# Kernel optimization log

Measured on AMD Instinct MI355X. Metric: run time of the kernel, lower is better.

## Reference

```python
"""Hybrid autoregressive decoder trunk with parallel gated token mixers (Griffin-style merge).

Each of DEPTH layers computes
  x <- x + 1/2 * SwiGLU(RMSNorm(x))                        (macaron half-step FFN #1)
  h  = RMSNorm(x);  z = h @ w_in                           (one combined input projection)
  z columns -> differential attention | mLSTM | stick-breaking attention | DSA sparse attention | 4 branch gates
  x <- x + (sum_b sigmoid(gate_b) * (o_b @ w_branch_b)) @ w_out
  x <- x + 1/2 * SwiGLU(RMSNorm(x))                        (macaron half-step FFN #2)
All mixers are causal. Inputs: x (BATCH, SEQ, D_MODEL) float32, positions (BATCH, SEQ) int32,
per-layer parameters stacked on a leading DEPTH axis. Output: (BATCH, SEQ, D_MODEL).
"""
import math
import jax, jax.numpy as jnp
from jax import lax

D_MODEL = 1024
BATCH = 8
SEQ = 4096
DEPTH = 2

HEAD_DIM = 64
ROPE_THETA = 500000.0
ROPE_FRAC = 4
QBLK = 128
EPS = 1e-6

DIFF_HEADS = 4
DIFF_DC = HEAD_DIM // 2
DIFF_DV = HEAD_DIM
MLSTM_HEADS = 4
MLSTM_DQK = HEAD_DIM
MLSTM_DV = HEAD_DIM
MLSTM_CHUNK = 64
CONV_W = 4
SB_HEADS = 4
SB_D = HEAD_DIM
DSA_HEADS = 4
DSA_D = HEAD_DIM
IDX_HEADS = 8
IDX_D = 32
DSA_TOPK_MAX = 256
N_BRANCH = 4
BRANCH_W = 4 * HEAD_DIM
D_FF = 2816

IN_COLS = (
    ("diff_q", DIFF_HEADS * 2 * DIFF_DC),
    ("diff_k", DIFF_HEADS * 2 * DIFF_DC),
    ("diff_v", DIFF_HEADS * DIFF_DV),
    ("ml_qk", 2 * MLSTM_HEADS * MLSTM_DQK),
    ("ml_v", MLSTM_HEADS * MLSTM_DV),
    ("ml_i", MLSTM_HEADS),
    ("ml_f", MLSTM_HEADS),
    ("ml_o", MLSTM_HEADS * MLSTM_DV),
    ("sb_q", SB_HEADS * SB_D),
    ("sb_k", SB_HEADS * SB_D),
    ("sb_v", SB_HEADS * SB_D),
    ("dsa_q", DSA_HEADS * DSA_D),
    ("dsa_k", DSA_D),
    ("dsa_v", DSA_D),
    ("idx_q", IDX_HEADS * IDX_D),
    ("idx_k", IDX_D),
    ("idx_w", IDX_HEADS),
    ("gates", N_BRANCH * D_MODEL),
)
N_IN = sum(w for _, w in IN_COLS)


def rmsnorm(x, g):
    xf = x.astype(jnp.float32)
    y = xf * lax.rsqrt(jnp.mean(xf * xf, axis=-1, keepdims=True) + EPS)
    return (y * g.astype(jnp.float32)).astype(x.dtype)


def rope(x, pos, rot_dim):
    half = rot_dim // 2
    inv = ROPE_THETA ** (-jnp.arange(half, dtype=jnp.float32) / half)
    ang = pos.astype(jnp.float32)[..., None] * inv
    ang = ang.reshape(ang.shape[:2] + (1,) * (x.ndim - 3) + (half,))
    cos, sin = jnp.cos(ang).astype(x.dtype), jnp.sin(ang).astype(x.dtype)
    x1, x2, rest = x[..., :half], x[..., half:rot_dim], x[..., rot_dim:]
    return jnp.concatenate([x1 * cos - x2 * sin, x1 * sin + x2 * cos, rest], axis=-1)


def split_cols(z):
    out, off = {}, 0
    for name, w in IN_COLS:
        out[name] = z[..., off:off + w]
        off += w
    return out


def causal_mask(q0, q1, strict):
    qpos = jnp.arange(q0, q1)[:, None]
    kpos = jnp.arange(q1)[None, :]
    return (kpos < qpos) if strict else (kpos <= qpos)


def sweep(block_fn, seq):
    return jnp.concatenate([block_fn(q0, q0 + QBLK) for q0 in range(0, seq, QBLK)], axis=1)


def swiglu(h, w_gu, w_down):
    g, u = jnp.split(h @ w_gu, 2, axis=-1)
    return (jax.nn.silu(g) * u) @ w_down


def causal_conv(x, w, b):
    y = lax.conv_general_dilated(x, w[:, None, :].astype(x.dtype), window_strides=(1,),
                                 padding=[(CONV_W - 1, 0)],
                                 dimension_numbers=("NWC", "WIO", "NWC"),
                                 feature_group_count=x.shape[-1])
    return y + b


def diff_attention(c, pos, qk_g, lam_p, head_g, layer_idx):
    B, S, _ = c["diff_q"].shape
    q = c["diff_q"].reshape(B, S, DIFF_HEADS, 2, DIFF_DC)
    k = c["diff_k"].reshape(B, S, DIFF_HEADS, 2, DIFF_DC)
    v = c["diff_v"].reshape(B, S, DIFF_HEADS, DIFF_DV)
    q = rope(rmsnorm(q, qk_g[0]), pos, DIFF_DC // ROPE_FRAC)
    k = rope(rmsnorm(k, qk_g[1]), pos, DIFF_DC // ROPE_FRAC)
    lam_init = 0.8 - 0.6 * math.exp(-0.3 * layer_idx)
    lp = lam_p.astype(jnp.float32)
    lam = jnp.exp(jnp.sum(lp[0] * lp[1])) - jnp.exp(jnp.sum(lp[2] * lp[3])) + lam_init
    scale = DIFF_DC ** -0.5

    def block(q0, q1):
        s = jnp.einsum("bqhcd,bkhcd->bhcqk", q[:, q0:q1], k[:, :q1]).astype(jnp.float32) * scale
        p = jax.nn.softmax(jnp.where(causal_mask(q0, q1, False), s, -jnp.inf), axis=-1)
        a = p[:, :, 0] - lam * p[:, :, 1]
        return jnp.einsum("bhqk,bkhd->bqhd", a.astype(v.dtype), v[:, :q1])

    o = rmsnorm(sweep(block, S), head_g) * (1.0 - lam_init)
    return o.reshape(B, S, DIFF_HEADS * DIFF_DV)


def mlstm_chunkwise(q, k, v, ig, lf):
    B, S, H, DK = q.shape
    DV = v.shape[-1]
    L = MLSTM_CHUNK
    NC = S // L

    def chunks(a):
        a = a.reshape((B, NC, L, H) + a.shape[3:])
        return jnp.moveaxis(a, (1, 3), (0, 2))

    tri = jnp.tril(jnp.ones((L, L), dtype=bool))

    def step(carry, inp):
        C, n, m = carry
        qb, kb, vb, ib, fb = inp
        b = jnp.cumsum(fb, axis=-1)
        dl = jnp.where(tri, b[..., :, None] - b[..., None, :] + ib[..., None, :], -jnp.inf)
        inter = b + m[..., None]
        mt = jnp.maximum(inter, jnp.max(dl, axis=-1))
        dw = jnp.exp(dl - mt[..., None])
        iw = jnp.exp(inter - mt)
        s = jnp.einsum("bhtd,bhsd->bhts", qb, kb) * dw
        num = iw[..., None] * jnp.einsum("bhtd,bhde->bhte", qb, C) + jnp.einsum("bhts,bhse->bhte", s, vb)
        den = iw * jnp.einsum("bhtd,bhd->bht", qb, n) + jnp.sum(s, axis=-1)
        h = num / jnp.maximum(jnp.abs(den), jnp.exp(-mt))[..., None]
        bl = b[..., -1]
        g = bl[..., None] - b + ib
        m_new = jnp.maximum(bl + m, jnp.max(g, axis=-1))
        decay = jnp.exp(bl + m - m_new)
        wk = jnp.exp(g - m_new[..., None])
        C = decay[..., None, None] * C + jnp.einsum("bhs,bhsd,bhse->bhde", wk, kb, vb)
        n = decay[..., None] * n + jnp.einsum("bhs,bhsd->bhd", wk, kb)
        return (C, n, m_new), h

    f32 = jnp.float32
    init = (jnp.zeros((B, H, DK, DV), f32), jnp.zeros((B, H, DK), f32), jnp.zeros((B, H), f32))
    _, hs = lax.scan(step, init, (chunks(q.astype(f32)), chunks(k.astype(f32)), chunks(v.astype(f32)),
                                  chunks(ig), chunks(lf)))
    return jnp.moveaxis(hs, (0, 2), (1, 3)).reshape(B, S, H, DV)


def mlstm(c, conv_w, conv_b, gate_b, head_g):
    B, S, _ = c["ml_v"].shape
    qk = jax.nn.silu(causal_conv(c["ml_qk"], conv_w, conv_b))
    q, k = jnp.split(qk, 2, axis=-1)
    q = q.reshape(B, S, MLSTM_HEADS, MLSTM_DQK) * (MLSTM_DQK ** -0.5)
    k = k.reshape(B, S, MLSTM_HEADS, MLSTM_DQK)
    v = c["ml_v"].reshape(B, S, MLSTM_HEADS, MLSTM_DV)
    gb = gate_b.astype(jnp.float32)
    ig = c["ml_i"].astype(jnp.float32) + gb[0]
    lf = jax.nn.log_sigmoid(c["ml_f"].astype(jnp.float32) + gb[1])
    h = mlstm_chunkwise(q, k, v, ig, lf).astype(c["ml_v"].dtype)
    o = jax.nn.sigmoid(c["ml_o"]).reshape(B, S, MLSTM_HEADS, MLSTM_DV)
    return (o * rmsnorm(h, head_g)).reshape(B, S, MLSTM_HEADS * MLSTM_DV)


def stick_breaking(c):
    B, S, _ = c["sb_q"].shape
    q = c["sb_q"].reshape(B, S, SB_HEADS, SB_D)
    k = c["sb_k"].reshape(B, S, SB_HEADS, SB_D)
    v = c["sb_v"].reshape(B, S, SB_HEADS, SB_D)
    scale = SB_D ** -0.5

    def block(q0, q1):
        z = jnp.einsum("bqhd,bkhd->bhqk", q[:, q0:q1], k[:, :q1]).astype(jnp.float32) * scale
        mask = causal_mask(q0, q1, True)
        log_1m = jnp.where(mask, jax.nn.log_sigmoid(-z), 0.0)
        after = lax.cumsum(log_1m, axis=3, reverse=True) - log_1m
        a = jnp.where(mask, jnp.exp(jax.nn.log_sigmoid(z) + after), 0.0)
        return jnp.einsum("bhqk,bkhd->bqhd", a.astype(v.dtype), v[:, :q1])

    return sweep(block, S).reshape(B, S, SB_HEADS * SB_D)


def dsa(c, pos, qk_g):
    B, S, _ = c["dsa_q"].shape
    q = rope(rmsnorm(c["dsa_q"].reshape(B, S, DSA_HEADS, DSA_D), qk_g[0]), pos, DSA_D // ROPE_FRAC)
    k = rope(rmsnorm(c["dsa_k"], qk_g[1]), pos, DSA_D // ROPE_FRAC)
    v = c["dsa_v"]
    qi = rope(c["idx_q"].reshape(B, S, IDX_HEADS, IDX_D), pos, IDX_D // ROPE_FRAC)
    ki = rope(c["idx_k"], pos, IDX_D // ROPE_FRAC)
    wi = c["idx_w"]
    topk = min(DSA_TOPK_MAX, S // 4)
    scale = DSA_D ** -0.5
    gather = jax.vmap(lambda a, i: a[i])

    def block(q0, q1):
        qpos = jnp.arange(q0, q1)
        r = jax.nn.relu(jnp.einsum("bqhd,bkd->bqhk", qi[:, q0:q1], ki[:, :q1]).astype(jnp.float32))
        score = jnp.einsum("bqh,bqhk->bqk", wi[:, q0:q1].astype(jnp.float32), r)
        score = jnp.where(jnp.arange(q1)[None, None, :] <= qpos[None, :, None], score, -jnp.inf)
        _, sel = lax.top_k(score, min(topk, q1))
        valid = sel <= qpos[None, :, None]
        ks, vs = gather(k, sel), gather(v, sel)
        s = jnp.einsum("bqhd,bqnd->bhqn", q[:, q0:q1], ks).astype(jnp.float32) * scale
        p = jax.nn.softmax(jnp.where(valid[:, None], s, -jnp.inf), axis=-1)
        return jnp.einsum("bhqn,bqnd->bqhd", p.astype(v.dtype), vs)

    return sweep(block, S).reshape(B, S, DSA_HEADS * DSA_D)


def setup_inputs(seed: int = 0) -> dict:
    key = jax.random.key(seed)
    ks = jax.random.split(key, 24)
    nrm = lambda k, shape, s: jax.random.normal(k, shape, jnp.float32) * s
    gain = lambda k, shape: 1.0 + 0.01 * jax.random.normal(k, shape, jnp.float32)
    ml_w = 2 * MLSTM_HEADS * MLSTM_DQK
    i_bias = nrm(ks[10], (DEPTH, MLSTM_HEADS), 0.1)
    f_bias = jnp.linspace(3.0, 6.0, MLSTM_HEADS)[None, :] + nrm(ks[11], (DEPTH, MLSTM_HEADS), 0.1)
    positions = (jnp.arange(SEQ, dtype=jnp.int32)[None, :]
                 + jax.random.randint(ks[1], (BATCH, 1), 0, 1024, dtype=jnp.int32))
    return {
        "x": nrm(ks[0], (BATCH, SEQ, D_MODEL), 1.0),
        "positions": positions,
        "ffn1_norm": gain(ks[2], (DEPTH, D_MODEL)),
        "ffn1_w_gu": nrm(ks[3], (DEPTH, D_MODEL, 2 * D_FF), D_MODEL ** -0.5),
        "ffn1_w_down": nrm(ks[4], (DEPTH, D_FF, D_MODEL), D_FF ** -0.5),
        "mix_norm": gain(ks[5], (DEPTH, D_MODEL)),
        "w_in": nrm(ks[6], (DEPTH, D_MODEL, N_IN), D_MODEL ** -0.5),
        "diff_qk_norm": gain(ks[7], (DEPTH, 2, DIFF_DC)),
        "diff_lambda": nrm(ks[8], (DEPTH, 4, DIFF_DC), 0.1),
        "diff_head_norm": gain(ks[9], (DEPTH, DIFF_DV)),
        "ml_conv_w": nrm(ks[12], (DEPTH, CONV_W, ml_w), CONV_W ** -0.5),
        "ml_conv_b": nrm(ks[13], (DEPTH, ml_w), 0.01),
        "ml_gate_bias": jnp.stack([i_bias, f_bias], axis=1),
        "ml_head_norm": gain(ks[14], (DEPTH, MLSTM_DV)),
        "dsa_qk_norm": gain(ks[15], (DEPTH, 2, DSA_D)),
        "w_branch": nrm(ks[16], (DEPTH, N_BRANCH, BRANCH_W, D_MODEL), BRANCH_W ** -0.5),
        "w_out": nrm(ks[17], (DEPTH, D_MODEL, D_MODEL), D_MODEL ** -0.5),
        "ffn2_norm": gain(ks[18], (DEPTH, D_MODEL)),
        "ffn2_w_gu": nrm(ks[19], (DEPTH, D_MODEL, 2 * D_FF), D_MODEL ** -0.5),
        "ffn2_w_down": nrm(ks[20], (DEPTH, D_FF, D_MODEL), D_FF ** -0.5),
    }


def reference(x, positions, ffn1_norm, ffn1_w_gu, ffn1_w_down, mix_norm, w_in, diff_qk_norm,
              diff_lambda, diff_head_norm, ml_conv_w, ml_conv_b, ml_gate_bias, ml_head_norm,
              dsa_qk_norm, w_branch, w_out, ffn2_norm, ffn2_w_gu, ffn2_w_down):
    B, S, _ = x.shape
    for l in range(DEPTH):
        x = x + 0.5 * swiglu(rmsnorm(x, ffn1_norm[l]), ffn1_w_gu[l], ffn1_w_down[l])
        h = rmsnorm(x, mix_norm[l])
        c = split_cols(h @ w_in[l])
        outs = (
            diff_attention(c, positions, diff_qk_norm[l], diff_lambda[l], diff_head_norm[l], l),
            mlstm(c, ml_conv_w[l], ml_conv_b[l], ml_gate_bias[l], ml_head_norm[l]),
            stick_breaking(c),
            dsa(c, positions, dsa_qk_norm[l]),
        )
        gates = jax.nn.sigmoid(c["gates"]).reshape(B, S, N_BRANCH, D_MODEL)
        y = gates[:, :, 0] * (outs[0] @ w_branch[l, 0])
        for bi in range(1, N_BRANCH):
            y = y + gates[:, :, bi] * (outs[bi] @ w_branch[l, bi])
        x = x + y @ w_out[l]
        x = x + 0.5 * swiglu(rmsnorm(x, ffn2_norm[l]), ffn2_w_gu[l], ffn2_w_down[l])
    return x
```

## Files before the change

kernel.hip:

```cpp
#include <hip/hip_runtime.h>
#include <hip/hip_cooperative_groups.h>
#include <cstdio>
#include <cstdint>
namespace cg = cooperative_groups;
#ifndef PROBE_DUP
#define PROBE_DUP 0
#endif
namespace pg8 {
#define PG8_LAS __attribute__((address_space(3)))
typedef unsigned short bf16_t;
typedef short bf16x8 __attribute__((ext_vector_type(8)));
typedef float f32x4 __attribute__((ext_vector_type(4)));
typedef unsigned u32x4 __attribute__((ext_vector_type(4)));
constexpr int BM = 256, BK = 64, HALF = 128, HTB = HALF * BK * 2  , STAGE_BYTES = 8 * HTB, NXCD = 8, WGM = 8;

__host__ __device__ __forceinline__ int lds_byte(int r, int c) { const int st = (r >> 4) * 2 + (c >> 5), rr = r & 15, cc = c & 31, ob = rr * 64 + cc * 2; return st * 1024 + (ob ^ (((ob >> 9) & 1) << 5)); }
__host__ __device__ __forceinline__ void stage_rc(int b, int& R, int& C) { const int st = b / 1024, sb = b % 1024, swz = sb ^ (((sb >> 9) & 1) << 5); R = (st >> 1) * 16 + swz / 64; C = (st & 1) * 32 + (swz % 64) / 2; }
__host__ __device__ __forceinline__ int perm32(int rho) { const int n = rho >> 4, i = rho & 15; return 8 * (i >> 2) + 4 * n + (i & 3); }

struct Unit { int pm, pn; };
struct Gemm { const bf16_t* A; const bf16_t* Bt; int M, N, K; };

struct StaticOrder {
    int nM, nN, nwg, G, c;
    __host__ __device__ void init(int M, int N, int G_, int c_) { nM = M / BM; nN = N / BM; nwg = nM * nN; G = G_; c = c_; }
    __host__ __device__ bool next(int i, Unit& u) const {
        const long L = (long)i * G + c; if (L >= nwg) return false;
        int wgid = (int)L; { const int q = nwg / NXCD, r = nwg % NXCD, xcd = wgid % NXCD, off = wgid / NXCD; wgid = (xcd < r ? xcd * (q + 1) : r * (q + 1) + (xcd - r) * q) + off; }
        const int nig = WGM * nN, gid = wgid / nig, fm = gid * WGM, gsz = (nM - fm) < WGM ? (nM - fm) : WGM;
        u.pm = fm + ((wgid % nig) % gsz); u.pn = (wgid % nig) / gsz; return true;
    }
    __device__ __forceinline__ void a_ready(const Unit&) const {}
    __device__ __forceinline__ void done(const Unit&) const {}
};

__device__ __forceinline__ unsigned cvt_pk_bf16(float lo, float hi) { unsigned r; asm volatile("v_cvt_pk_bf16_f32 %0, %1, %2" : "=v"(r) : "v"(lo), "v"(hi)); return r; }
template <class Epi, class Sched, bool ALIGN_EPI = false, bool SP2 = false>
__device__ __forceinline__ void gemm_phase(PG8_LAS unsigned char* lds, const Gemm g, const Sched& S, const Epi& E, const int wave_in) {
    unsigned z_ = 0u; asm volatile("" : "+v"(z_)); int w_ = wave_in; asm volatile("" : "+s"(w_));
    const int tid_ = w_ * 64 + (int)__builtin_amdgcn_mbcnt_hi(~0u, __builtin_amdgcn_mbcnt_lo(~0u, z_));
    const int tid = tid_, wid = __builtin_amdgcn_readfirstlane(tid >> 6), lane = tid & 63, wr = wid >> 2, wc = wid & 3, fr = lane & 15, fq = lane >> 4;
    const int K = g.K, nt = K / BK;
    unsigned voffA[2], voffB[2];
#pragma unroll
    for (int i = 0; i < 2; ++i) { int R, C; stage_rc(tid * 16 + i * 8192, R, C); const int Rb = Epi::PERM ? ((R & ~31) + perm32(R & 31)) : R;
        voffA[i] = (unsigned)(R * K + C) * 2u; voffB[i] = (unsigned)(Rb * K + C) * 2u; }
    const size_t kstep = (size_t)(BK * 2);
    const size_t hstep = (size_t)HALF * K * 2;
    const size_t tstep = 2 * hstep;
    const unsigned ldsw = (unsigned)wid * 1024u;
    const int aoff = lds_byte(wr * 64 + fr, fq * 8), boff = lds_byte(wc * 32 + fr, fq * 8);
#define PG8_SA(b, h) (((b) * 2 + (h)) * HTB)
#define PG8_SB(b, h) ((4 + (b) * 2 + (h)) * HTB)
#define PG8_STAGE(bufoff, gbase, voff) do { _Pragma("unroll") for (int _i = 0; _i < 2; ++_i) \
        __builtin_amdgcn_global_load_lds((const unsigned*)((const char*)(gbase) + (voff)[_i]), (PG8_LAS unsigned*)(lds + (bufoff) + ldsw + _i * 8192), 16, 0, 0); } while (0)
#define PG8_LDA(dst, b, h) do { _Pragma("unroll") for (int m = 0; m < 4; ++m) _Pragma("unroll") for (int k = 0; k < 2; ++k) dst[m][k] = *(const PG8_LAS bf16x8*)(lds + PG8_SA(b, h) + aoff + m * 2048 + k * 1024); } while (0)
#define PG8_LDB(dst, b, h) do { _Pragma("unroll") for (int n = 0; n < 2; ++n) _Pragma("unroll") for (int k = 0; k < 2; ++k) dst[n][k] = *(const PG8_LAS bf16x8*)(lds + PG8_SB(b, h) + boff + n * 2048 + k * 1024); } while (0)
#define PG8_MMA(ai, bj, At, Bt) do { __builtin_amdgcn_s_setprio(1); _Pragma("unroll") for (int m = 0; m < 4; ++m) _Pragma("unroll") for (int n = 0; n < 2; ++n) _Pragma("unroll") for (int k = 0; k < 2; ++k) \
        acc[ai][bj][m][n] = __builtin_amdgcn_mfma_f32_16x16x32_bf16(Bt[n][k], At[m][k], acc[ai][bj][m][n], 0, 0, 0); __builtin_amdgcn_s_setprio(0); } while (0)
#define PG8_WAIT_V(n) asm volatile("s_waitcnt vmcnt(" #n ")" ::: "memory")
#define PG8_WAIT_L(n) asm volatile("s_waitcnt lgkmcnt(" #n ")" ::: "memory")
#define PG8_BAR __builtin_amdgcn_s_barrier()
#define PG8_SCHED __builtin_amdgcn_sched_barrier(0)
    Unit cur, nxt; int ui = 0;
    if (!S.next(0, cur)) return;
    f32x4 acc[2][2][4][2];
#pragma unroll
    for (int a = 0; a < 2; ++a)
#pragma unroll
        for (int b = 0; b < 2; ++b)
#pragma unroll
            for (int m = 0; m < 4; ++m)
#pragma unroll
                for (int n = 0; n < 2; ++n) acc[a][b][m][n] = (f32x4){0.f, 0.f, 0.f, 0.f};
    bf16x8 At[4][2], B0[2][2], B1[2][2];
    const char* cA = (const char*)g.A + (size_t)cur.pm * tstep; const char* cB = (const char*)g.Bt + (size_t)cur.pn * tstep;
    S.a_ready(cur);
    if constexpr (SP2) {
        PG8_STAGE(PG8_SB(0, 0), cB, voffB); PG8_STAGE(PG8_SB(0, 1), cB + hstep, voffB); PG8_STAGE(PG8_SA(0, 0), cA, voffA); PG8_STAGE(PG8_SA(0, 1), cA + hstep, voffA);
        if (wr == 1) PG8_BAR;
        PG8_WAIT_V(2); PG8_BAR;
        PG8_STAGE(PG8_SB(1, 0), cB + kstep, voffB); PG8_STAGE(PG8_SA(1, 0), cA + kstep, voffA); PG8_STAGE(PG8_SB(1, 1), cB + hstep + kstep, voffB);
        PG8_WAIT_V(6); PG8_BAR;
    } else {
        PG8_STAGE(PG8_SB(0, 0), cB, voffB); PG8_STAGE(PG8_SA(0, 0), cA, voffA); PG8_STAGE(PG8_SB(0, 1), cB + hstep, voffB); PG8_STAGE(PG8_SA(0, 1), cA + hstep, voffA);
        if (wr == 1) PG8_BAR;
        PG8_WAIT_V(4); PG8_BAR;
        PG8_STAGE(PG8_SB(1, 0), cB + kstep, voffB); PG8_STAGE(PG8_SA(1, 0), cA + kstep, voffA); PG8_STAGE(PG8_SB(1, 1), cB + hstep + kstep, voffB);
        PG8_WAIT_V(6); PG8_BAR;
    }
    for (;;) {
        const bool has_next = S.next(ui + 1, nxt);
        const char* nA = has_next ? (const char*)g.A + (size_t)nxt.pm * tstep : cA; const char* nB = has_next ? (const char*)g.Bt + (size_t)nxt.pn * tstep : cB;
        for (int t = 0; t < nt; t += 2) {
            const bool last = (t == nt - 2);
            const char* a1 = cA + (size_t)(t + 1) * kstep;
            const char* a2 = last ? nA : cA + (size_t)(t + 2) * kstep; const char* b2 = last ? nB : cB + (size_t)(t + 2) * kstep;
            const char* a3 = a2 + kstep; const char* b3 = b2 + kstep;
            if (last && has_next) S.a_ready(nxt);
            if constexpr (SP2) {
            PG8_LDB(B0, 0, 0); PG8_LDB(B1, 0, 1); PG8_SCHED; PG8_LDA(At, 0, 0); PG8_STAGE(PG8_SA(1, 1), a1 + hstep, voffA);
            PG8_WAIT_V(8); PG8_WAIT_L(0); PG8_BAR; PG8_MMA(0, 0, At, B0); PG8_MMA(0, 1, At, B1); PG8_BAR; PG8_SCHED;
            PG8_LDA(At, 0, 1); PG8_STAGE(PG8_SB(0, 0), b2, voffB); PG8_STAGE(PG8_SB(0, 1), b2 + hstep, voffB); PG8_STAGE(PG8_SA(0, 0), a2, voffA);
            PG8_WAIT_V(8); PG8_WAIT_L(0); PG8_BAR; PG8_MMA(1, 0, At, B0); PG8_MMA(1, 1, At, B1); PG8_BAR; PG8_SCHED;
            PG8_LDB(B0, 1, 0); PG8_LDB(B1, 1, 1); PG8_SCHED; PG8_LDA(At, 1, 0); PG8_STAGE(PG8_SA(0, 1), a2 + hstep, voffA);
            PG8_WAIT_V(8); PG8_WAIT_L(0); PG8_BAR; PG8_MMA(0, 0, At, B0); PG8_MMA(0, 1, At, B1); PG8_BAR; PG8_SCHED;
            PG8_LDA(At, 1, 1); PG8_STAGE(PG8_SB(1, 0), b3, voffB); PG8_STAGE(PG8_SB(1, 1), b3 + hstep, voffB); PG8_STAGE(PG8_SA(1, 0), a3, voffA);
            PG8_WAIT_V(8); PG8_WAIT_L(0); PG8_BAR; PG8_MMA(1, 0, At, B0); PG8_MMA(1, 1, At, B1); PG8_BAR; PG8_SCHED;
            } else {
            PG8_LDB(B0, 0, 0); PG8_SCHED; PG8_LDA(At, 0, 0); PG8_STAGE(PG8_SA(1, 1), a1 + hstep, voffA);
            PG8_WAIT_L(8); PG8_BAR; PG8_WAIT_L(0); PG8_MMA(0, 0, At, B0); PG8_BAR; PG8_SCHED;
            PG8_LDB(B1, 0, 1); PG8_STAGE(PG8_SB(0, 0), b2, voffB);
            PG8_BAR; PG8_WAIT_L(0); PG8_MMA(0, 1, At, B1); PG8_BAR;
            PG8_LDA(At, 0, 1); PG8_STAGE(PG8_SA(0, 0), a2, voffA);
            PG8_BAR; PG8_WAIT_L(0); PG8_MMA(1, 0, At, B0); PG8_BAR; PG8_SCHED;
            PG8_STAGE(PG8_SB(0, 1), b2 + hstep, voffB);
            PG8_WAIT_V(6); PG8_BAR; PG8_MMA(1, 1, At, B1); PG8_BAR;
            PG8_LDB(B0, 1, 0); PG8_SCHED; PG8_LDA(At, 1, 0); PG8_STAGE(PG8_SA(0, 1), a2 + hstep, voffA);
            PG8_WAIT_L(8); PG8_BAR; PG8_WAIT_L(0); PG8_MMA(0, 0, At, B0); PG8_BAR; PG8_SCHED;
            PG8_LDB(B1, 1, 1); PG8_STAGE(PG8_SB(1, 0), b3, voffB);
            PG8_BAR; PG8_WAIT_L(0); PG8_MMA(0, 1, At, B1); PG8_BAR;
            PG8_LDA(At, 1, 1); PG8_STAGE(PG8_SA(1, 0), a3, voffA);
            PG8_BAR; PG8_WAIT_L(0); PG8_MMA(1, 0, At, B0); PG8_BAR; PG8_SCHED;
            PG8_STAGE(PG8_SB(1, 1), b3 + hstep, voffB);
            PG8_WAIT_V(6); PG8_BAR; PG8_MMA(1, 1, At, B1); PG8_BAR;
            }
        }
        if constexpr (ALIGN_EPI) { if (wr == 0) PG8_BAR; }
        if constexpr (!Epi::AFTER_DRAIN) { E(acc, cur, wr, wc, fr, fq); S.done(cur); }
        if (!has_next) break;
#pragma unroll
        for (int a = 0; a < 2; ++a)
#pragma unroll
            for (int b = 0; b < 2; ++b)
#pragma unroll
                for (int m = 0; m < 4; ++m)
#pragma unroll
                    for (int n = 0; n < 2; ++n) acc[a][b][m][n] = (f32x4){0.f, 0.f, 0.f, 0.f};
        cur = nxt; cA = nA; cB = nB; ++ui;
        if constexpr (ALIGN_EPI) { if (wr == 1) PG8_BAR; }
    }
    PG8_WAIT_V(0);
    if constexpr (!ALIGN_EPI) { if (wr == 0) PG8_BAR; }
    PG8_BAR;
    if constexpr (Epi::AFTER_DRAIN) { E.fused(acc, cur, wr, wc, fr, fq, lds, wid, lane); S.done(cur); }
#undef PG8_SA
#undef PG8_SB
#undef PG8_STAGE
#undef PG8_LDA
#undef PG8_LDB
#undef PG8_MMA
#undef PG8_WAIT_V
#undef PG8_WAIT_L
#undef PG8_BAR
#undef PG8_SCHED
}
}
#define LAS __attribute__((address_space(3)))
typedef unsigned short bf16;
typedef float f32x4 __attribute__((ext_vector_type(4)));
typedef float f32x16 __attribute__((ext_vector_type(16)));
typedef unsigned u32x4 __attribute__((ext_vector_type(4)));
typedef unsigned u32x2 __attribute__((ext_vector_type(2)));
typedef short s16x8 __attribute__((ext_vector_type(8)));

constexpr int NB = 8, SEQ = 4096, T = NB * SEQ, D = 1024, FF = 2816, DEPTH = 2, NIN = 7344, ZP = 3072, ZSP = 256;
constexpr int NTHR = 512, NWAVES = 8;
constexpr int LDS_BYTES = 147456;
constexpr float EPS = 1e-6f;

constexpr size_t MiB = (size_t)1 << 20;
constexpr size_t WS_CTL = 0;
constexpr size_t WS_W = 1 * MiB, WL_STRIDE = 52 * MiB;
constexpr size_t WL_GU1 = 0, WL_D1 = 11534336, WL_INA = 17301504, WL_G = 24117248, WL_BR = 32505856, WL_OUT = 34603008, WL_GU2 = 36700160, WL_D2 = 48234496;
constexpr size_t WS_HN = 106 * MiB, WS_BIG = 170 * MiB, WS_ZS = 362 * MiB, WS_O = 394 * MiB, WS_IK = 458 * MiB, WS_END = 460 * MiB;
constexpr size_t OB_STRIDE = (size_t)T * 256 * 2;

struct Params {
    const float* x; const int* pos;
    const float *ffn1_norm, *ffn1_gu, *ffn1_down, *mix_norm, *w_in, *diff_qk_norm, *diff_lambda, *diff_head_norm, *ml_conv_w, *ml_conv_b, *ml_gate_bias, *ml_head_norm,
        *dsa_qk_norm, *w_branch, *w_out, *ffn2_norm, *ffn2_gu, *ffn2_down;
    float* out; unsigned char* ws;
};

__device__ __forceinline__ unsigned f2bf(float f) { unsigned u = __float_as_uint(f); return (u + 0x7fffu + ((u >> 16) & 1u)) >> 16; }
__device__ __forceinline__ unsigned pk2(float lo, float hi) { return f2bf(lo) | (f2bf(hi) << 16); }
__device__ __forceinline__ float bflo(unsigned w) { return __uint_as_float(w << 16); }
__device__ __forceinline__ float bfhi(unsigned w) { return __uint_as_float(w & 0xffff0000u); }
__device__ __forceinline__ float wave_sum(float v) {
#pragma unroll
    for (int o = 1; o < 64; o <<= 1) v += __shfl_xor(v, o);
    return v;
}
__device__ __forceinline__ float wave_max(float v) {
#pragma unroll
    for (int o = 1; o < 64; o <<= 1) v = fmaxf(v, __shfl_xor(v, o));
    return v;
}
__device__ __forceinline__ int lane_fresh() { unsigned z = 0u; asm volatile("" : "+v"(z)); return (int)__builtin_amdgcn_mbcnt_hi(~0u, __builtin_amdgcn_mbcnt_lo(~0u, z)); }
__device__ __forceinline__ int tid_fresh(int wv) { int w = wv; asm volatile("" : "+s"(w)); return w * 64 + lane_fresh(); }
#define LDS_WAIT() asm volatile("s_waitcnt lgkmcnt(0)" ::: "memory")
__device__ __forceinline__ float sigmoidf_(float x) { return 1.f / (1.f + __expf(-x)); }

struct EpiSwiglu {
    static constexpr bool PERM = true, AFTER_DRAIN = false;
    bf16* O;
    __device__ __forceinline__ void operator()(const f32x4 (&acc)[2][2][4][2], const pg8::Unit& u, int wr, int wc, int fr_in, int fq_in) const {
        const int ln_ = lane_fresh(); const int fr = ln_ & 15, fq = ln_ >> 4; (void)fr_in; (void)fq_in;
        const int row0 = u.pm * 256 + wr * 64 + fr, col0 = u.pn * 128 + wc * 32 + 8 * fq;
#pragma unroll
        for (int ai = 0; ai < 2; ++ai)
#pragma unroll
            for (int m = 0; m < 4; ++m) {
                bf16* rowp = O + (size_t)(row0 + ai * 128 + m * 16) * FF + col0;
                float r[8];
#pragma unroll
                for (int n = 0; n < 2; ++n)
#pragma unroll
                    for (int j = 0; j < 4; ++j) { const float g = acc[ai][0][m][n][j], uu = acc[ai][1][m][n][j]; r[4 * n + j] = g * sigmoidf_(g) * uu; }
                u32x4 w; w.x = pk2(r[0], r[1]); w.y = pk2(r[2], r[3]); w.z = pk2(r[4], r[5]); w.w = pk2(r[6], r[7]);
                *(u32x4*)rowp = w;
            }
    }
};
struct EpiResid {
    static constexpr bool PERM = true, AFTER_DRAIN = false;
    const float* base; float* out; float scale;
    __device__ __forceinline__ void operator()(const f32x4 (&acc)[2][2][4][2], const pg8::Unit& u, int wr, int wc, int fr_in, int fq_in) const {
        const int ln_ = lane_fresh(); const int fr = ln_ & 15, fq = ln_ >> 4; (void)fr_in; (void)fq_in;
        const int row0 = u.pm * 256 + wr * 64 + fr, col0 = u.pn * 256 + wc * 32 + 8 * fq;
#pragma unroll
        for (int ai = 0; ai < 2; ++ai)
#pragma unroll
            for (int m = 0; m < 4; ++m) {
                const size_t ro = (size_t)(row0 + ai * 128 + m * 16) * D + col0;
#pragma unroll
                for (int bj = 0; bj < 2; ++bj)
#pragma unroll
                    for (int n = 0; n < 2; ++n) { const f32x4 b = *(const f32x4*)(base + ro + bj * 128 + 4 * n); *(f32x4*)(out + ro + bj * 128 + 4 * n) = b + acc[ai][bj][m][n] * scale; }
            }
    }
};
struct EpiZ {
    static constexpr bool PERM = true, AFTER_DRAIN = false;
    bf16* Z; float* ZS;
    __device__ __forceinline__ void operator()(const f32x4 (&acc)[2][2][4][2], const pg8::Unit& u, int wr, int wc, int fr_in, int fq_in) const {
        const int ln_ = lane_fresh(); const int fr = ln_ & 15, fq = ln_ >> 4; (void)fr_in; (void)fq_in;
        const int row0 = u.pm * 256 + wr * 64 + fr, cw = wc * 32 + 8 * fq;
        if (u.pn < 12) {
#pragma unroll
            for (int ai = 0; ai < 2; ++ai)
#pragma unroll
                for (int m = 0; m < 4; ++m) {
                    bf16* rowp = Z + (size_t)(row0 + ai * 128 + m * 16) * ZP + u.pn * 256 + cw;
#pragma unroll
                    for (int bj = 0; bj < 2; ++bj) { const f32x4 v0 = acc[ai][bj][m][0], v1 = acc[ai][bj][m][1];
                        u32x4 w; w.x = pk2(v0[0], v0[1]); w.y = pk2(v0[2], v0[3]); w.z = pk2(v1[0], v1[1]); w.w = pk2(v1[2], v1[3]);
                        *(u32x4*)(rowp + bj * 128) = w; }
                }
        } else {
#pragma unroll
            for (int ai = 0; ai < 2; ++ai)
#pragma unroll
                for (int m = 0; m < 4; ++m) {
                    float* rowp = ZS + (size_t)(row0 + ai * 128 + m * 16) * ZSP + cw;
#pragma unroll
                    for (int bj = 0; bj < 2; ++bj)
#pragma unroll
                        for (int n = 0; n < 2; ++n) *(f32x4*)(rowp + bj * 128 + 4 * n) = acc[ai][bj][m][n];
                }
        }
    }
};
struct EpiSig {
    static constexpr bool PERM = true, AFTER_DRAIN = false;
    bf16* SG;
    __device__ __forceinline__ void operator()(const f32x4 (&acc)[2][2][4][2], const pg8::Unit& u, int wr, int wc, int fr_in, int fq_in) const {
        const int ln_ = lane_fresh(); const int fr = ln_ & 15, fq = ln_ >> 4; (void)fr_in; (void)fq_in;
        const int row0 = u.pm * 256 + wr * 64 + fr, col0 = u.pn * 256 + wc * 32 + 8 * fq;
#pragma unroll
        for (int ai = 0; ai < 2; ++ai)
#pragma unroll
            for (int m = 0; m < 4; ++m) {
                bf16* rowp = SG + (size_t)(row0 + ai * 128 + m * 16) * D + col0;
#pragma unroll
                for (int bj = 0; bj < 2; ++bj) { const f32x4 v0 = acc[ai][bj][m][0], v1 = acc[ai][bj][m][1];
                    u32x4 w; w.x = pk2(sigmoidf_(v0[0]), sigmoidf_(v0[1])); w.y = pk2(sigmoidf_(v0[2]), sigmoidf_(v0[3]));
                    w.z = pk2(sigmoidf_(v1[0]), sigmoidf_(v1[1])); w.w = pk2(sigmoidf_(v1[2]), sigmoidf_(v1[3]));
                    *(u32x4*)(rowp + bj * 128) = w; }
            }
    }
};
struct EpiGate {
    static constexpr bool PERM = true, AFTER_DRAIN = false;
    const bf16* SG; float* YF; bf16* YB; int mode;
    __device__ __forceinline__ void operator()(const f32x4 (&acc)[2][2][4][2], const pg8::Unit& u, int wr, int wc, int fr_in, int fq_in) const {
        const int ln_ = lane_fresh(); const int fr = ln_ & 15, fq = ln_ >> 4; (void)fr_in; (void)fq_in;
        const int row0 = u.pm * 256 + wr * 64 + fr, col0 = u.pn * 256 + wc * 32 + 8 * fq;
#pragma unroll
        for (int ai = 0; ai < 2; ++ai)
#pragma unroll
            for (int m = 0; m < 4; ++m) {
                const size_t ro = (size_t)(row0 + ai * 128 + m * 16) * D + col0;
#pragma unroll
                for (int bj = 0; bj < 2; ++bj) {
                    const u32x4 sg = *(const u32x4*)(SG + ro + bj * 128);
                    f32x4 g0 = (f32x4){bflo(sg.x), bfhi(sg.x), bflo(sg.y), bfhi(sg.y)}, g1 = (f32x4){bflo(sg.z), bfhi(sg.z), bflo(sg.w), bfhi(sg.w)};
                    f32x4 v0 = g0 * acc[ai][bj][m][0], v1 = g1 * acc[ai][bj][m][1];
                    float* yp = YF + ro + bj * 128;
                    if (mode != 0) { v0 = v0 + *(const f32x4*)yp; v1 = v1 + *(const f32x4*)(yp + 4); }
                    if (mode != 2) { *(f32x4*)yp = v0; *(f32x4*)(yp + 4) = v1; }
                    else { u32x4 w; w.x = pk2(v0[0], v0[1]); w.y = pk2(v0[2], v0[3]); w.z = pk2(v1[0], v1[1]); w.w = pk2(v1[2], v1[3]); *(u32x4*)(YB + ro + bj * 128) = w; }
                }
            }
    }
};

template <class Epi>
__device__ __forceinline__ void run_gemm(LAS unsigned char* lds, const bf16* A, const bf16* Bt, int M, int N, int K, const Epi& E, int wv) {
    pg8::Gemm g{A, Bt, M, N, K}; pg8::StaticOrder S; S.init(M, N, (int)gridDim.x, (int)blockIdx.x);
    pg8::gemm_phase<Epi, pg8::StaticOrder, true, true>((PG8_LAS unsigned char*)lds, g, S, E, wv);
}

__device__ __forceinline__ void tr_item(const float* W, int K, int srcN, int c0, int nv, bf16* WT, int r0, int k0, LAS float* scr, int lane) {
    const int c = lane & 31;
#pragma unroll 8
    for (int i = 0; i < 32; ++i) { const int kk = 2 * i + (lane >> 5); scr[kk * 33 + c] = (c < nv) ? W[(size_t)(k0 + kk) * srcN + c0 + c] : 0.f; }
    LDS_WAIT();
    const int c8 = lane & 7;
#pragma unroll
    for (int j = 0; j < 4; ++j) { const int n = (lane >> 3) + 8 * j; const LAS float* s = scr + (8 * c8) * 33 + n;
        u32x4 o; o.x = pk2(s[0 * 33], s[1 * 33]); o.y = pk2(s[2 * 33], s[3 * 33]); o.z = pk2(s[4 * 33], s[5 * 33]); o.w = pk2(s[6 * 33], s[7 * 33]);
        if (n < nv) *(u32x4*)(WT + (size_t)(r0 + n) * K + k0 + 8 * c8) = o; }
    LDS_WAIT();
}
struct SegRun { int base, gw, ngw, lane; LAS float* scr; };
__device__ __forceinline__ void run_seg(SegRun& R, const float* W, int K, int srcN, int c0, int ncols, bf16* WT, int r0) {
    const int nblk = (ncols + 31) >> 5, nitems = (K >> 6) * nblk;
    int first = (R.gw - (R.base % R.ngw) + R.ngw) % R.ngw;
    for (int it = first; it < nitems; it += R.ngw) { const int kb = it / nblk, nb = it - kb * nblk; const int nv = min(32, ncols - nb * 32);
        tr_item(W, K, srcN, c0 + nb * 32, nv, WT, r0 + nb * 32, kb * 64, R.scr, R.lane); }
    R.base += nitems;
}
__device__ __forceinline__ void convert_weights(const Params& p, int l, SegRun& R) {
    unsigned char* wl = p.ws + WS_W + (size_t)l * WL_STRIDE;
    for (int f = 0; f < 2; ++f) {
        const float* gu = (f ? p.ffn2_gu : p.ffn1_gu) + (size_t)l * D * 2 * FF; bf16* gut = (bf16*)(wl + (f ? WL_GU2 : WL_GU1));
        for (int sg = 0; sg < 44; ++sg) run_seg(R, gu, D, 2 * FF, sg * 128, 128, gut, (sg % 22) * 256 + (sg / 22) * 128);
        const float* dn = (f ? p.ffn2_down : p.ffn1_down) + (size_t)l * FF * D; bf16* dnt = (bf16*)(wl + (f ? WL_D2 : WL_D1));
        run_seg(R, dn, FF, D, 0, D, dnt, 0);
    }
    const float* wi = p.w_in + (size_t)l * D * NIN; bf16* ina = (bf16*)(wl + WL_INA);
    run_seg(R, wi, D, NIN, 0, 768, ina, 0);
    run_seg(R, wi, D, NIN, 768, 512, ina, 768);
    run_seg(R, wi, D, NIN, 1280, 256, ina, 1280);
    run_seg(R, wi, D, NIN, 1544, 256, ina, 1536);
    run_seg(R, wi, D, NIN, 1800, 768, ina, 1792);
    run_seg(R, wi, D, NIN, 2568, 256, ina, 2560);
    run_seg(R, wi, D, NIN, 2952, 256, ina, 2816);
    run_seg(R, wi, D, NIN, 2824, 128, ina, 3072);
    run_seg(R, wi, D, NIN, 3208, 40, ina, 3200);
    run_seg(R, wi, D, NIN, 1536, 8, ina, 3240);
    run_seg(R, wi, D, NIN, 3248, 4096, (bf16*)(wl + WL_G), 0);
    for (int b = 0; b < 4; ++b) run_seg(R, p.w_branch + ((size_t)l * 4 + b) * 256 * D, 256, D, 0, D, (bf16*)(wl + WL_BR) + (size_t)b * D * 256, 0);
    run_seg(R, p.w_out + (size_t)l * D * D, D, D, 0, D, (bf16*)(wl + WL_OUT), 0);
    for (int i = R.gw * 64 + R.lane; i < 80 * 128; i += R.ngw * 64) *((u32x4*)(ina + (size_t)3248 * D) + i) = (u32x4){0u, 0u, 0u, 0u};
}

__device__ __forceinline__ void rms_rows(const float* X, const float* g, bf16* HN, int gw, int ngw, int lane) {
    f32x4 gv[4];
#pragma unroll
    for (int j = 0; j < 4; ++j) gv[j] = ((const f32x4*)g)[lane + 64 * j];
    for (int m = gw; m < T; m += ngw) {
        const f32x4* xr = (const f32x4*)(X + (size_t)m * D) + lane;
        f32x4 v[4]; float s = 0.f;
#pragma unroll
        for (int j = 0; j < 4; ++j) { v[j] = xr[64 * j]; s += (v[j].x * v[j].x + v[j].y * v[j].y) + (v[j].z * v[j].z + v[j].w * v[j].w); }
        const float r = 1.f / sqrtf(wave_sum(s) * (1.f / D) + EPS);
        unsigned long long* o8 = (unsigned long long*)(HN + (size_t)m * D) + lane;
#pragma unroll
        for (int j = 0; j < 4; ++j) { const f32x4 y = v[j] * r * gv[j]; o8[64 * j] = (unsigned long long)pk2(y.x, y.y) | ((unsigned long long)pk2(y.z, y.w) << 32); }
    }
}

__device__ __forceinline__ void sincos_red(float ang, float& sn, float& cs) {
    const float n = rintf(ang * 0.15915494309189535f);
    float r = fmaf(-n, 6.28125f, ang); r = fmaf(-n, 0.0019353071795864769f, r);
    sn = __sinf(r); cs = __cosf(r);
}
template <int HALF>
__device__ __forceinline__ void rope4(float (&v)[4], int sl, float pos) {
    constexpr int LH = HALF / 4;
    float pv[4];
#pragma unroll
    for (int j = 0; j < 4; ++j) pv[j] = __shfl_xor(v[j], LH);
    if (sl < 2 * LH) {
        const bool first = sl < LH; const int i0 = (sl & (LH - 1)) * 4;
#pragma unroll
        for (int j = 0; j < 4; ++j) {
            constexpr float I4[4] = {1.0f, 0.03760603070259094f, 0.0014142135623842478f, 5.318296098266728e-05f};
            constexpr float I8[8] = {1.0f, 0.1939227432012558f, 0.03760603070259094f, 0.007292664609849453f, 0.0014142135623842478f, 0.00027424818836152554f, 5.318296098266728e-05f, 1.0313386155758053e-05f};
            const float inv = (HALF == 4) ? I4[j] : (i0 ? I8[4 + j] : I8[j]);
            float sn, cs; sincos_red(pos * inv, sn, cs);
            v[j] = first ? (v[j] * cs - pv[j] * sn) : (pv[j] * sn + v[j] * cs);
        }
    }
}
__device__ __forceinline__ void prep_phase(const Params& p, int l, int gw, int ngw, int lane) {
    bf16* Z = (bf16*)(p.ws + WS_BIG); float* ZS = (float*)(p.ws + WS_ZS); bf16* IK = (bf16*)(p.ws + WS_IK);
    const float* dg = p.diff_qk_norm + l * 64; const float* sg = p.dsa_qk_norm + l * 128;
    for (int tok = gw; tok < T; tok += ngw) {
        const float pos = (float)p.pos[tok];
#pragma unroll
        for (int which = 0; which < 2; ++which) {
            unsigned long long* ptr = (unsigned long long*)(Z + (size_t)tok * ZP + which * 256) + lane;
            const unsigned long long w = *ptr; float v[4] = {bflo((unsigned)w), bfhi((unsigned)w), bflo((unsigned)(w >> 32)), bfhi((unsigned)(w >> 32))};
            float ss = (v[0] * v[0] + v[1] * v[1]) + (v[2] * v[2] + v[3] * v[3]);
            ss += __shfl_xor(ss, 1); ss += __shfl_xor(ss, 2); ss += __shfl_xor(ss, 4);
            const float r = 1.f / sqrtf(ss * (1.f / 32.f) + EPS);
            const f32x4 g = *(const f32x4*)(dg + which * 32 + (lane & 7) * 4);
#pragma unroll
            for (int j = 0; j < 4; ++j) v[j] = v[j] * r * g[j];
            rope4<4>(v, lane & 7, pos);
            if (which == 0) {
#pragma unroll
                for (int j = 0; j < 4; ++j) v[j] *= 0.17677669529663687f;
            }
            *ptr = (unsigned long long)pk2(v[0], v[1]) | ((unsigned long long)pk2(v[2], v[3]) << 32);
        }
        {
            unsigned long long* ptr = (unsigned long long*)(Z + (size_t)tok * ZP + 2560) + lane;
            const unsigned long long w = *ptr; float v[4] = {bflo((unsigned)w), bfhi((unsigned)w), bflo((unsigned)(w >> 32)), bfhi((unsigned)(w >> 32))};
            float ss = (v[0] * v[0] + v[1] * v[1]) + (v[2] * v[2] + v[3] * v[3]);
            ss += __shfl_xor(ss, 1); ss += __shfl_xor(ss, 2); ss += __shfl_xor(ss, 4); ss += __shfl_xor(ss, 8);
            const float r = 1.f / sqrtf(ss * (1.f / 64.f) + EPS);
            const f32x4 g = *(const f32x4*)(sg + (lane & 15) * 4);
#pragma unroll
            for (int j = 0; j < 4; ++j) v[j] = v[j] * r * g[j];
            rope4<8>(v, lane & 15, pos);
#pragma unroll
            for (int j = 0; j < 4; ++j) v[j] *= 0.125f;
            *ptr = (unsigned long long)pk2(v[0], v[1]) | ((unsigned long long)pk2(v[2], v[3]) << 32);
        }
        {
            unsigned long long* ptr = (unsigned long long*)(Z + (size_t)tok * ZP + 2816) + lane;
            const unsigned long long w = *ptr; float v[4] = {bflo((unsigned)w), bfhi((unsigned)w), bflo((unsigned)(w >> 32)), bfhi((unsigned)(w >> 32))};
            rope4<4>(v, lane & 7, pos);
            *ptr = (unsigned long long)pk2(v[0], v[1]) | ((unsigned long long)pk2(v[2], v[3]) << 32);
        }
        {
            float* ptr = ZS + (size_t)tok * ZSP + (lane & 15) * 4;
            const f32x4 x = *(const f32x4*)ptr; float v[4] = {x[0], x[1], x[2], x[3]};
            float ss = (v[0] * v[0] + v[1] * v[1]) + (v[2] * v[2] + v[3] * v[3]);
            ss += __shfl_xor(ss, 1); ss += __shfl_xor(ss, 2); ss += __shfl_xor(ss, 4); ss += __shfl_xor(ss, 8);
            const float r = 1.f / sqrtf(ss * (1.f / 64.f) + EPS);
            const f32x4 g = *(const f32x4*)(sg + 64 + (lane & 15) * 4);
#pragma unroll
            for (int j = 0; j < 4; ++j) v[j] = v[j] * r * g[j];
            rope4<8>(v, lane & 15, pos);
            if (lane < 16) *(f32x4*)ptr = (f32x4){v[0], v[1], v[2], v[3]};
        }
        {
            const float* ptr = ZS + (size_t)tok * ZSP + 128 + (lane & 7) * 4;
            const f32x4 x = *(const f32x4*)ptr; float v[4] = {x[0], x[1], x[2], x[3]};
            rope4<4>(v, lane & 7, pos);
            if (lane < 8) *((unsigned long long*)(IK + (size_t)tok * 32) + lane) = (unsigned long long)pk2(v[0], v[1]) | ((unsigned long long)pk2(v[2], v[3]) << 32);
        }
    }
}
__device__ __forceinline__ void mlstm_item(const Params& p, int l, int bh, LAS unsigned char* lds, int wv) {
    const int tid = tid_fresh(wv), lane = tid & 63, b = bh >> 2, h = bh & 3;
    const bf16* Z = (const bf16*)(p.ws + WS_BIG); const float* ZS = (const float*)(p.ws + WS_ZS); bf16* O1 = (bf16*)(p.ws + WS_O + OB_STRIDE);
    LAS float* nv = (LAS float*)lds; LAS float* bc = nv + 64; LAS float* igs = bc + 64; LAS float* wks = igs + 64; LAS float* sc = wks + 64;
    LAS float* Qs = sc + 64; LAS float* Ks = Qs + 64 * 65; LAS float* Vs = Ks + 64 * 65; LAS float* Ss = Vs + 64 * 65; LAS float* Cs = Ss + 64 * 65;
    for (int i = tid; i < 64 * 65; i += NTHR) Cs[i] = 0.f;
    if (tid < 64) nv[tid] = 0.f;
    float mcar = 0.f;
    const int r = tid >> 3, sg = tid & 7;
    const int cc0 = sg * 16; const int ch0 = (cc0 < 64) ? (h * 64 + cc0) : (256 + h * 64 + cc0 - 64);
    const float* cw0 = p.ml_conv_w + (size_t)l * 4 * 512; const float* cb0 = p.ml_conv_b + (size_t)l * 512;
    const int zc0 = (cc0 < 64) ? (768 + h * 64 + cc0) : (1024 + h * 64 + cc0 - 64);
    const float gb_i = p.ml_gate_bias[(l * 2 + 0) * 4 + h], gb_f = p.ml_gate_bias[(l * 2 + 1) * 4 + h];
    const float qsc = (cc0 < 64) ? 0.125f : 1.0f;
    __syncthreads();
    for (int c = 0; c < 64; ++c) {
        const int t0 = c * 64; const size_t tok0 = (size_t)b * SEQ + t0;
        const float* cw = cw0; const float* cb = cb0; asm volatile("" : "+s"(cw), "+s"(cb));
        {
            float y[16];
#pragma unroll
            for (int i = 0; i < 16; ++i) y[i] = cb[ch0 + i];
#pragma unroll
            for (int j = 0; j < 4; ++j) {
                const int tt = t0 + r - 3 + j;
                if (tt >= 0) {
                    const u32x4* xp = (const u32x4*)(Z + ((size_t)b * SEQ + tt) * ZP + zc0); const u32x4 x0 = xp[0], x1 = xp[1];
                    const float xv[16] = {bflo(x0.x), bfhi(x0.x), bflo(x0.y), bfhi(x0.y), bflo(x0.z), bfhi(x0.z), bflo(x0.w), bfhi(x0.w),
                                          bflo(x1.x), bfhi(x1.x), bflo(x1.y), bfhi(x1.y), bflo(x1.z), bfhi(x1.z), bflo(x1.w), bfhi(x1.w)};
#pragma unroll
                    for (int i = 0; i < 16; ++i) y[i] = fmaf(cw[j * 512 + ch0 + i], xv[i], y[i]);
                }
            }
            LAS float* dst = (cc0 < 64) ? (Qs + r * 65 + cc0) : (Ks + r * 65 + cc0 - 64);
#pragma unroll
            for (int i = 0; i < 16; ++i) dst[i] = y[i] * sigmoidf_(y[i]) * qsc;
            const u32x4 vv = *(const u32x4*)(Z + (tok0 + r) * ZP + 1280 + h * 64 + sg * 8);
            LAS float* vd = Vs + r * 65 + sg * 8;
            vd[0] = bflo(vv.x); vd[1] = bfhi(vv.x); vd[2] = bflo(vv.y); vd[3] = bfhi(vv.y); vd[4] = bflo(vv.z); vd[5] = bfhi(vv.z); vd[6] = bflo(vv.w); vd[7] = bfhi(vv.w);
        }
        if (tid < 64) {
            const float ig = ZS[(tok0 + tid) * ZSP + 168 + h] + gb_i;
            const float fz = ZS[(tok0 + tid) * ZSP + 172 + h] + gb_f;
            const float lf = fminf(fz, 0.f) - log1pf(__expf(-fabsf(fz)));
            float bsum = lf;
#pragma unroll
            for (int d = 1; d < 64; d <<= 1) { const float n = __shfl_up(bsum, d); if (lane >= d) bsum += n; }
            const float bl = __shfl(bsum, 63);
            const float g = bl - bsum + ig;
            const float mnew = fmaxf(bl + mcar, wave_max(g));
            bc[tid] = bsum; igs[tid] = ig; wks[tid] = __expf(g - mnew);
            if (tid == 0) { sc[0] = mnew; sc[1] = __expf(bl + mcar - mnew); sc[2] = bl; }
        }
        __syncthreads();
        const float bt = bc[r];
        float mx = -INFINITY;
#pragma unroll
        for (int i = 0; i < 8; ++i) { const int s = sg * 8 + i; const float dli = (s <= r) ? (bt - bc[s] + igs[s]) : -INFINITY; mx = fmaxf(mx, dli); }
        mx = fmaxf(mx, __shfl_xor(mx, 1)); mx = fmaxf(mx, __shfl_xor(mx, 2)); mx = fmaxf(mx, __shfl_xor(mx, 4));
        const float inter = bt + mcar; const float mt = fmaxf(inter, mx); const float iw = __expf(inter - mt);
        float ssum = 0.f;
#pragma unroll 1
        for (int i = 0; i < 8; ++i) { const int s = sg * 8 + i; float dot = 0.f;
#pragma unroll 16
            for (int d = 0; d < 64; ++d) dot = fmaf(Qs[r * 65 + d], Ks[s * 65 + d], dot);
            const float dli = (s <= r) ? (bt - bc[s] + igs[s]) : -INFINITY;
            const float sv = dot * __expf(dli - mt); Ss[r * 65 + s] = sv; ssum += sv; }
        ssum += __shfl_xor(ssum, 1); ssum += __shfl_xor(ssum, 2); ssum += __shfl_xor(ssum, 4);
        float qn = 0.f;
#pragma unroll
        for (int d = 0; d < 64; ++d) qn = fmaf(Qs[r * 65 + d], nv[d], qn);
        const float den = iw * qn + ssum;
        __syncthreads();
        {
            float num[8];
#pragma unroll
            for (int i = 0; i < 8; ++i) num[i] = 0.f;
#pragma unroll 8
            for (int d = 0; d < 64; ++d) { const float qd = Qs[r * 65 + d];
#pragma unroll
                for (int i = 0; i < 8; ++i) num[i] = fmaf(qd, Cs[d * 65 + sg * 8 + i], num[i]); }
#pragma unroll
            for (int i = 0; i < 8; ++i) num[i] *= iw;
#pragma unroll 8
            for (int s = 0; s < 64; ++s) { const float sv = Ss[r * 65 + s];
#pragma unroll
                for (int i = 0; i < 8; ++i) num[i] = fmaf(sv, Vs[s * 65 + sg * 8 + i], num[i]); }
            const float dn = 1.f / fmaxf(fabsf(den), __expf(-mt));
            float hs = 0.f;
#pragma unroll
            for (int i = 0; i < 8; ++i) { num[i] *= dn; hs = fmaf(num[i], num[i], hs); }
            hs += __shfl_xor(hs, 1); hs += __shfl_xor(hs, 2); hs += __shfl_xor(hs, 4);
            const float rr = 1.f / sqrtf(hs * (1.f / 64.f) + EPS);
            const u32x4 og = *(const u32x4*)(Z + (tok0 + r) * ZP + 1536 + h * 64 + sg * 8);
            const float ogv[8] = {bflo(og.x), bfhi(og.x), bflo(og.y), bfhi(og.y), bflo(og.z), bfhi(og.z), bflo(og.w), bfhi(og.w)};
            const float* hg = p.ml_head_norm + l * 64 + sg * 8;
            float o[8];
#pragma unroll
            for (int i = 0; i < 8; ++i) o[i] = sigmoidf_(ogv[i]) * (num[i] * rr * hg[i]);
            u32x4 w; w.x = pk2(o[0], o[1]); w.y = pk2(o[2], o[3]); w.z = pk2(o[4], o[5]); w.w = pk2(o[6], o[7]);
            *(u32x4*)(O1 + (tok0 + r) * 256 + h * 64 + sg * 8) = w;
        }
        __syncthreads();
        {
            const float decay = sc[1];
            float cacc[8]; float nacc = 0.f;
#pragma unroll
            for (int i = 0; i < 8; ++i) cacc[i] = 0.f;
#pragma unroll 8
            for (int s = 0; s < 64; ++s) { const float kw = wks[s] * Ks[s * 65 + r]; nacc += kw;
#pragma unroll
                for (int i = 0; i < 8; ++i) cacc[i] = fmaf(kw, Vs[s * 65 + sg * 8 + i], cacc[i]); }
#pragma unroll
            for (int i = 0; i < 8; ++i) Cs[r * 65 + sg * 8 + i] = decay * Cs[r * 65 + sg * 8 + i] + cacc[i];
            if (sg == 0) nv[r] = decay * nv[r] + nacc;
            mcar = sc[0];
        }
        __syncthreads();
    }
}

__device__ __forceinline__ void diff_item(const Params& p, int l, int bh, int qt, LAS unsigned char* lds, int wv) {
    const int tid = tid_fresh(wv), b = bh >> 2, h = bh & 3, q0 = qt * 128;
    const bf16* Z = (const bf16*)(p.ws + WS_BIG); bf16* O0 = (bf16*)(p.ws + WS_O);
    LAS float* Kt = (LAS float*)lds; LAS float* Vt = Kt + 64 * 64;
    const int ql = tid >> 2, part = tid & 3, c = part & 1, dvh = part >> 1, t = q0 + ql; const size_t tok = (size_t)b * SEQ + t;
    const float* lp = p.diff_lambda + l * 128; float s01 = 0.f, s23 = 0.f, gqm = 0.f, gkm = 0.f;
#pragma unroll 2
    for (int i = 0; i < 32; ++i) { s01 = fmaf(lp[i], lp[32 + i], s01); s23 = fmaf(lp[64 + i], lp[96 + i], s23);
        gqm = fmaxf(gqm, fabsf(p.diff_qk_norm[l * 64 + i])); gkm = fmaxf(gkm, fabsf(p.diff_qk_norm[l * 64 + 32 + i])); }
    const float lam_init = 0.8f - 0.6f * __expf(-0.3f * (float)l); const float lam = __expf(s01) - __expf(s23) + lam_init;
    const float coff = 5.65685424949238f * gqm * gkm;
    float q[32], o[32];
    { const u32x4* qp = (const u32x4*)(Z + tok * ZP + h * 64 + c * 32);
#pragma unroll
      for (int i = 0; i < 4; ++i) { const u32x4 w = qp[i]; q[8 * i] = bflo(w.x); q[8 * i + 1] = bfhi(w.x); q[8 * i + 2] = bflo(w.y); q[8 * i + 3] = bfhi(w.y); q[8 * i + 4] = bflo(w.z); q[8 * i + 5] = bfhi(w.z); q[8 * i + 6] = bflo(w.w); q[8 * i + 7] = bfhi(w.w); } }
#pragma unroll
    for (int i = 0; i < 32; ++i) o[i] = 0.f;
    float lsum = 0.f;
    const int nkt = (q0 + 128) / 64;
    const int lk = tid >> 3, lsg = tid & 7;
    for (int kt = 0; kt < nkt; ++kt) {
        __syncthreads();
        { const size_t ktok = (size_t)b * SEQ + kt * 64 + lk;
          const bf16* src = Z + ktok * ZP + ((lsg < 4) ? (256 + h * 64 + lsg * 16) : (512 + h * 64 + (lsg - 4) * 16));
          const u32x4 x0 = ((const u32x4*)src)[0], x1 = ((const u32x4*)src)[1];
          LAS float* dst = ((lsg < 4) ? (Kt + lk * 64 + lsg * 16) : (Vt + lk * 64 + (lsg - 4) * 16));
          *(LAS f32x4*)(dst) = (f32x4){bflo(x0.x), bfhi(x0.x), bflo(x0.y), bfhi(x0.y)}; *(LAS f32x4*)(dst + 4) = (f32x4){bflo(x0.z), bfhi(x0.z), bflo(x0.w), bfhi(x0.w)};
          *(LAS f32x4*)(dst + 8) = (f32x4){bflo(x1.x), bfhi(x1.x), bflo(x1.y), bfhi(x1.y)}; *(LAS f32x4*)(dst + 12) = (f32x4){bflo(x1.z), bfhi(x1.z), bflo(x1.w), bfhi(x1.w)}; }
        __syncthreads();
        const int kmax = t - kt * 64 + 1;
        for (int key = 0; key < 64; ++key) {
            const LAS f32x4* kr = (const LAS f32x4*)(Kt + key * 64 + c * 32);
            float s = 0.f;
#pragma unroll
            for (int i = 0; i < 8; ++i) { const f32x4 kv = kr[i]; s = fmaf(q[4 * i], kv[0], s); s = fmaf(q[4 * i + 1], kv[1], s); s = fmaf(q[4 * i + 2], kv[2], s); s = fmaf(q[4 * i + 3], kv[3], s); }
            const float pe = (key < kmax) ? __expf(s - coff) : 0.f;
            lsum += pe;
            const LAS f32x4* vr = (const LAS f32x4*)(Vt + key * 64 + dvh * 32);
#pragma unroll
            for (int i = 0; i < 8; ++i) { const f32x4 vv = vr[i]; o[4 * i] = fmaf(pe, vv[0], o[4 * i]); o[4 * i + 1] = fmaf(pe, vv[1], o[4 * i + 1]); o[4 * i + 2] = fmaf(pe, vv[2], o[4 * i + 2]); o[4 * i + 3] = fmaf(pe, vv[3], o[4 * i + 3]); }
        }
    }
    const float inv = 1.f / lsum; float ss = 0.f;
#pragma unroll
    for (int i = 0; i < 32; ++i) { const float my = o[i] * inv; const float ot = __shfl_xor(my, 1); o[i] = (c == 0) ? (my - lam * ot) : (ot - lam * my); ss = fmaf(o[i], o[i], ss); }
    ss += __shfl_xor(ss, 2);
    const float rr = (1.f - lam_init) / sqrtf(ss * (1.f / 64.f) + EPS);
    if (c == 0) {
        const float* hg = p.diff_head_norm + l * 64 + dvh * 32; u32x4* dst = (u32x4*)(O0 + tok * 256 + h * 64 + dvh * 32);
#pragma unroll
        for (int i = 0; i < 4; ++i) { u32x4 w; w.x = pk2(o[8 * i] * rr * hg[8 * i], o[8 * i + 1] * rr * hg[8 * i + 1]); w.y = pk2(o[8 * i + 2] * rr * hg[8 * i + 2], o[8 * i + 3] * rr * hg[8 * i + 3]);
            w.z = pk2(o[8 * i + 4] * rr * hg[8 * i + 4], o[8 * i + 5] * rr * hg[8 * i + 5]); w.w = pk2(o[8 * i + 6] * rr * hg[8 * i + 6], o[8 * i + 7] * rr * hg[8 * i + 7]); dst[i] = w; }
    }
    __syncthreads();
}

__device__ __forceinline__ unsigned pkbf(float lo, float hi) { unsigned r; asm("v_cvt_pk_bf16_f32 %0, %1, %2" : "=v"(r) : "v"(lo), "v"(hi)); return r; }
__device__ __forceinline__ void diffm_item(const Params& p, int l, int bh, int qb, LAS unsigned char* lds, int wv) {
    const int tid = tid_fresh(wv), lane = tid & 63, half = lane >> 5, r32 = lane & 31, b = bh >> 2, h = bh & 3;
    const bf16* Z = (const bf16*)(p.ws + WS_BIG); bf16* O0 = (bf16*)(p.ws + WS_O);
    LAS bf16* Ks = (LAS bf16*)lds; LAS bf16* Vt = Ks + 64 * 72;
    const float* lp = p.diff_lambda + l * 128; float s01 = 0.f, s23 = 0.f, gqm = 0.f, gkm = 0.f;
#pragma unroll 2
    for (int i = 0; i < 32; ++i) { s01 = fmaf(lp[i], lp[32 + i], s01); s23 = fmaf(lp[64 + i], lp[96 + i], s23);
        gqm = fmaxf(gqm, fabsf(p.diff_qk_norm[l * 64 + i])); gkm = fmaxf(gkm, fabsf(p.diff_qk_norm[l * 64 + 32 + i])); }
    const float lam_init = 0.8f - 0.6f * __expf(-0.3f * (float)l); const float lam = __expf(s01) - __expf(s23) + lam_init;
    const float coff = 5.65685424949238f * gqm * gkm;
    const int qw = qb * 256 + 32 * wv;
    const size_t tokb = (size_t)b * SEQ;
    s16x8 qf[2][2];
    { const bf16* qp = Z + (tokb + qw + r32) * ZP + h * 64 + half * 8;
#pragma unroll
      for (int c = 0; c < 2; ++c)
#pragma unroll
          for (int s = 0; s < 2; ++s) qf[c][s] = *(const s16x8*)(qp + c * 32 + 16 * s); }
    f32x16 oacc[2][2];
#pragma unroll
    for (int c = 0; c < 2; ++c)
#pragma unroll
        for (int db = 0; db < 2; ++db)
#pragma unroll
            for (int r = 0; r < 16; ++r) oacc[c][db][r] = 0.f;
    float ls0 = 0.f, ls1 = 0.f;
    const int nt = (qb + 1) * 4;
    const int kkey = tid >> 3, kch = tid & 7, vkey = tid & 63, vdc = tid >> 6;
    const bf16* kgp = Z + (tokb + kkey) * ZP + 256 + h * 64 + kch * 8;
    const bf16* vgp = Z + (tokb + vkey) * ZP + 512 + h * 64 + vdc * 8;
    u32x4 kreg = *(const u32x4*)kgp, vreg = *(const u32x4*)vgp;
#pragma unroll 1
    for (int t = 0; t < nt; ++t) {
        __syncthreads();
        *(LAS u32x4*)(Ks + kkey * 72 + kch * 8) = kreg;
        { LAS bf16* vd = Vt + (vdc * 8) * 72 + vkey;
          vd[0] = (bf16)(vreg.x & 0xffffu); vd[72] = (bf16)(vreg.x >> 16); vd[144] = (bf16)(vreg.y & 0xffffu); vd[216] = (bf16)(vreg.y >> 16);
          vd[288] = (bf16)(vreg.z & 0xffffu); vd[360] = (bf16)(vreg.z >> 16); vd[432] = (bf16)(vreg.w & 0xffffu); vd[504] = (bf16)(vreg.w >> 16); }
        __syncthreads();
        if (t + 1 < nt) { kreg = *(const u32x4*)(kgp + (size_t)(t + 1) * 64 * ZP); vreg = *(const u32x4*)(vgp + (size_t)(t + 1) * 64 * ZP); }
        const int k0 = t * 64;
#pragma unroll 1
        for (int sub = 0; sub < 2; ++sub) {
            const int kb = k0 + 32 * sub;
            if (kb <= qw + 31) {
                f32x16 s0, s1;
#pragma unroll
                for (int r = 0; r < 16; ++r) { s0[r] = 0.f; s1[r] = 0.f; }
                const LAS bf16* kr = Ks + (32 * sub + r32) * 72 + 8 * half;
#pragma unroll
                for (int s = 0; s < 2; ++s) {
                    const s16x8 a0 = *(const LAS s16x8*)(kr + 16 * s), a1 = *(const LAS s16x8*)(kr + 32 + 16 * s);
                    s0 = __builtin_amdgcn_mfma_f32_32x32x16_bf16(a0, qf[0][s], s0, 0, 0, 0);
                    s1 = __builtin_amdgcn_mfma_f32_32x32x16_bf16(a1, qf[1][s], s1, 0, 0, 0);
                }
                const bool diag = (kb + 31 > qw);
#pragma unroll
                for (int r = 0; r < 16; ++r) {
                    float p0 = __expf(s0[r] - coff), p1 = __expf(s1[r] - coff);
                    if (diag) { const int key = kb + 8 * (r >> 2) + 4 * half + (r & 3); if (key > qw + r32) { p0 = 0.f; p1 = 0.f; } }
                    ls0 += p0; ls1 += p1; s0[r] = p0; s1[r] = p1;
                }
#pragma unroll
                for (int s = 0; s < 2; ++s) {
                    u32x4 w0, w1;
                    w0.x = pkbf(s0[8 * s], s0[8 * s + 1]); w0.y = pkbf(s0[8 * s + 2], s0[8 * s + 3]); w0.z = pkbf(s0[8 * s + 4], s0[8 * s + 5]); w0.w = pkbf(s0[8 * s + 6], s0[8 * s + 7]);
                    w1.x = pkbf(s1[8 * s], s1[8 * s + 1]); w1.y = pkbf(s1[8 * s + 2], s1[8 * s + 3]); w1.z = pkbf(s1[8 * s + 4], s1[8 * s + 5]); w1.w = pkbf(s1[8 * s + 6], s1[8 * s + 7]);
                    const s16x8 pf0 = __builtin_bit_cast(s16x8, w0), pf1 = __builtin_bit_cast(s16x8, w1);
#pragma unroll
                    for (int db = 0; db < 2; ++db) {
                        const LAS bf16* vr = Vt + (db * 32 + r32) * 72 + 32 * sub + 16 * s + 4 * half;
                        const u32x2 v0 = *(const LAS u32x2*)vr, v1 = *(const LAS u32x2*)(vr + 8);
                        const u32x4 vv = (u32x4){v0.x, v0.y, v1.x, v1.y};
                        const s16x8 vf = __builtin_bit_cast(s16x8, vv);
                        oacc[0][db] = __builtin_amdgcn_mfma_f32_32x32x16_bf16(vf, pf0, oacc[0][db], 0, 0, 0);
                        oacc[1][db] = __builtin_amdgcn_mfma_f32_32x32x16_bf16(vf, pf1, oacc[1][db], 0, 0, 0);
                    }
                }
            }
        }
    }
    ls0 += __shfl_xor(ls0, 32); ls1 += __shfl_xor(ls1, 32);
    const float i0 = 1.f / ls0, i1 = lam / ls1;
    float ss = 0.f;
#pragma unroll
    for (int db = 0; db < 2; ++db)
#pragma unroll
        for (int r = 0; r < 16; ++r) { const float v = oacc[0][db][r] * i0 - oacc[1][db][r] * i1; oacc[0][db][r] = v; ss = fmaf(v, v, ss); }
    ss += __shfl_xor(ss, 32);
    const float rr = (1.f - lam_init) / sqrtf(ss * (1.f / 64.f) + EPS);
    const float* hg = p.diff_head_norm + l * 64;
    bf16* orow = O0 + (tokb + qw + r32) * 256 + h * 64;
#pragma unroll
    for (int db = 0; db < 2; ++db)
#pragma unroll
        for (int g = 0; g < 4; ++g) { const int d0 = db * 32 + 8 * g + 4 * half; const f32x4 gg = *(const f32x4*)(hg + d0);
            u32x2 w; w.x = pkbf(oacc[0][db][4 * g] * rr * gg[0], oacc[0][db][4 * g + 1] * rr * gg[1]); w.y = pkbf(oacc[0][db][4 * g + 2] * rr * gg[2], oacc[0][db][4 * g + 3] * rr * gg[3]);
            *(u32x2*)(orow + d0) = w; }
    __syncthreads();
}

__device__ __forceinline__ void sb_item(const Params& p, int bh, int g, LAS unsigned char* lds, int wv) {
    const int tid = tid_fresh(wv), lane = tid & 63, w = tid >> 6, b = bh >> 2, h = bh & 3;
    const bf16* Z = (const bf16*)(p.ws + WS_BIG); bf16* O2 = (bf16*)(p.ws + WS_O + 2 * OB_STRIDE);
    LAS float* KV = (LAS float*)lds + w * 4096;
    const int t0 = g * 512 + w * 64, t = t0 + lane; const size_t tok = (size_t)b * SEQ + t;
    float q[64], o[64];
    { const u32x4* qp = (const u32x4*)(Z + tok * ZP + 1792 + h * 64);
#pragma unroll
      for (int i = 0; i < 8; ++i) { const u32x4 x = qp[i]; q[8 * i] = bflo(x.x); q[8 * i + 1] = bfhi(x.x); q[8 * i + 2] = bflo(x.y); q[8 * i + 3] = bfhi(x.y); q[8 * i + 4] = bflo(x.z); q[8 * i + 5] = bfhi(x.z); q[8 * i + 6] = bflo(x.w); q[8 * i + 7] = bfhi(x.w); } }
#pragma unroll
    for (int i = 0; i < 64; ++i) o[i] = 0.f;
    float R = 0.f;
    const int lkey = lane >> 1, lhalf = lane & 1;
    for (int slo = t0 + 32; slo >= 0; slo -= 32) {
        asm volatile("s_waitcnt lgkmcnt(0)" ::: "memory");
        { const size_t ktok = (size_t)b * SEQ + slo + lkey;
          const u32x4* ks = (const u32x4*)(Z + ktok * ZP + 2048 + h * 64 + lhalf * 32); const u32x4* vs = (const u32x4*)(Z + ktok * ZP + 2304 + h * 64 + lhalf * 32);
          LAS float* kd = KV + lkey * 128 + lhalf * 32; LAS float* vd = kd + 64;
#pragma unroll
          for (int i = 0; i < 4; ++i) { const u32x4 x = ks[i]; *(LAS f32x4*)(kd + 8 * i) = (f32x4){bflo(x.x), bfhi(x.x), bflo(x.y), bfhi(x.y)}; *(LAS f32x4*)(kd + 8 * i + 4) = (f32x4){bflo(x.z), bfhi(x.z), bflo(x.w), bfhi(x.w)}; }
#pragma unroll
          for (int i = 0; i < 4; ++i) { const u32x4 x = vs[i]; *(LAS f32x4*)(vd + 8 * i) = (f32x4){bflo(x.x), bfhi(x.x), bflo(x.y), bfhi(x.y)}; *(LAS f32x4*)(vd + 8 * i + 4) = (f32x4){bflo(x.z), bfhi(x.z), bflo(x.w), bfhi(x.w)}; } }
        asm volatile("s_waitcnt lgkmcnt(0)" ::: "memory");
        for (int kk = 31; kk >= 0; --kk) {
            const int s = slo + kk; const bool act = s < t;
            const LAS f32x4* kr = (const LAS f32x4*)(KV + kk * 128);
            float z = 0.f;
#pragma unroll
            for (int i = 0; i < 16; ++i) { const f32x4 kv = kr[i]; z = fmaf(q[4 * i], kv[0], z); z = fmaf(q[4 * i + 1], kv[1], z); z = fmaf(q[4 * i + 2], kv[2], z); z = fmaf(q[4 * i + 3], kv[3], z); }
            z *= 0.125f;
            const float lb = fminf(z, 0.f) - __logf(1.f + __expf(-fabsf(z)));
            const float a = act ? __expf(lb + R) : 0.f;
            R += act ? (lb - z) : 0.f;
#pragma unroll
            for (int i = 0; i < 16; ++i) { const f32x4 vv = kr[16 + i]; o[4 * i] = fmaf(a, vv[0], o[4 * i]); o[4 * i + 1] = fmaf(a, vv[1], o[4 * i + 1]); o[4 * i + 2] = fmaf(a, vv[2], o[4 * i + 2]); o[4 * i + 3] = fmaf(a, vv[3], o[4 * i + 3]); }
        }
        if (__all(R < -104.f)) break;
    }
    u32x4* dst = (u32x4*)(O2 + tok * 256 + h * 64);
#pragma unroll
    for (int i = 0; i < 8; ++i) { u32x4 x; x.x = pk2(o[8 * i], o[8 * i + 1]); x.y = pk2(o[8 * i + 2], o[8 * i + 3]); x.z = pk2(o[8 * i + 4], o[8 * i + 5]); x.w = pk2(o[8 * i + 6], o[8 * i + 7]); dst[i] = x; }
    asm volatile("s_waitcnt lgkmcnt(0)" ::: "memory");
}
constexpr size_t WS_MLS = 460 * MiB, WS_DEC = WS_MLS + 5 * 32 * 4096 * 4, WS_UN = 463 * MiB, WS_NV = WS_UN + 512 * 1024, WS_UT = 464 * MiB, WS_CT = 496 * MiB, WS_END2 = 512 * MiB;
constexpr int MLN = 32 * 4096;
__device__ __forceinline__ void ml_prepass(const Params& p, int l, int bh, int lane) {
    const int b = bh >> 2, h = bh & 3; const float* ZS = (const float*)(p.ws + WS_ZS);
    float* MLS = (float*)(p.ws + WS_MLS); float* DEC = (float*)(p.ws + WS_DEC);
    const float gb_i = p.ml_gate_bias[(l * 2 + 0) * 4 + h], gb_f = p.ml_gate_bias[(l * 2 + 1) * 4 + h];
    float cA = 0.f, cB = 0.f;
#pragma unroll 1
    for (int c4 = 0; c4 < 16; ++c4) {
        float igv[4], fzv[4];
#pragma unroll
        for (int k = 0; k < 4; ++k) { const size_t tok = (size_t)b * SEQ + (c4 * 4 + k) * 64 + lane; igv[k] = ZS[tok * ZSP + 168 + h]; fzv[k] = ZS[tok * ZSP + 172 + h]; }
#pragma unroll
        for (int k = 0; k < 4; ++k) {
            const int c = c4 * 4 + k;
            const float ig = igv[k] + gb_i, fz = fzv[k] + gb_f;
            const float lf = fminf(fz, 0.f) - __logf(1.f + __expf(-fabsf(fz)));
            float bsum = lf;
#pragma unroll
            for (int d = 1; d < 64; d <<= 1) { const float n = __shfl_up(bsum, d); if (lane >= d) bsum += n; }
            const float bl = __shfl(bsum, 63);
            const float a = ig - bsum;
            float pm = a;
#pragma unroll
            for (int d = 1; d < 64; d <<= 1) { const float n = __shfl_up(pm, d); if (lane >= d) pm = fmaxf(pm, n); }
            const float gmax = bl + __shfl(pm, 63);
            const int ti = bh * 4096 + c * 64 + lane;
            MLS[ti] = bsum; MLS[MLN + ti] = a; MLS[2 * MLN + ti] = pm;
            cA = (lane == c) ? bl : cA; cB = (lane == c) ? gmax : cB;
        }
    }
    float sA = cA, sB = cB;
#pragma unroll
    for (int d = 1; d < 64; d <<= 1) { const float pA = __shfl_up(sA, d), pB = __shfl_up(sB, d); if (lane >= d) { sB = fmaxf(pB + sA, sB); sA = pA + sA; } }
    const float m_out = fmaxf(sA, sB);
    float m_in = __shfl_up(m_out, 1); if (lane == 0) m_in = 0.f;
    DEC[bh * 64 + lane] = __expf(cA + m_in - m_out);
    asm volatile("s_waitcnt vmcnt(0)" ::: "memory");
#pragma unroll 1
    for (int c4 = 0; c4 < 16; ++c4) {
        float bsv[4], av[4], pmv[4];
#pragma unroll
        for (int k = 0; k < 4; ++k) { const int ti = bh * 4096 + (c4 * 4 + k) * 64 + lane; bsv[k] = MLS[ti]; av[k] = MLS[MLN + ti]; pmv[k] = MLS[2 * MLN + ti]; }
#pragma unroll
        for (int k = 0; k < 4; ++k) {
            const int c = c4 * 4 + k;
            const float mi = __shfl(m_in, c), mo = __shfl(m_out, c), bl = __shfl(cA, c);
            const int ti = bh * 4096 + c * 64 + lane;
            const float mt = bsv[k] + fmaxf(mi, pmv[k]);
            MLS[2 * MLN + ti] = mt; MLS[3 * MLN + ti] = __expf(bl + av[k] - mo); MLS[4 * MLN + ti] = __expf(bsv[k] + mi - mt);
        }
    }
}
__device__ __forceinline__ void ml_conv8(const bf16* Z, const float* cw, const float* cb, int b, int t, int ch0, float (&y)[8]) {
    const f32x4 b0 = *(const f32x4*)(cb + ch0), b1 = *(const f32x4*)(cb + ch0 + 4);
    y[0] = b0[0]; y[1] = b0[1]; y[2] = b0[2]; y[3] = b0[3]; y[4] = b1[0]; y[5] = b1[1]; y[6] = b1[2]; y[7] = b1[3];
#pragma unroll
    for (int j = 0; j < 4; ++j) {
        const int tt = t - 3 + j;
        if (tt >= 0) {
            const u32x4 x = *(const u32x4*)(Z + ((size_t)b * SEQ + tt) * ZP + 768 + ch0);
            const f32x4 w0 = *(const f32x4*)(cw + j * 512 + ch0), w1 = *(const f32x4*)(cw + j * 512 + ch0 + 4);
            y[0] = fmaf(w0[0], bflo(x.x), y[0]); y[1] = fmaf(w0[1], bfhi(x.x), y[1]); y[2] = fmaf(w0[2], bflo(x.y), y[2]); y[3] = fmaf(w0[3], bfhi(x.y), y[3]);
            y[4] = fmaf(w1[0], bflo(x.z), y[4]); y[5] = fmaf(w1[1], bfhi(x.z), y[5]); y[6] = fmaf(w1[2], bflo(x.w), y[6]); y[7] = fmaf(w1[3], bfhi(x.w), y[7]);
        }
    }
#pragma unroll
    for (int i = 0; i < 8; ++i) y[i] = y[i] * sigmoidf_(y[i]);
}
__device__ __forceinline__ void mlB_item(const Params& p, int l, int bh, int ci, LAS unsigned char* lds, int wv) {
    const int tid = tid_fresh(wv), lane = tid & 63, half = lane >> 5, r32 = lane & 31, b = bh >> 2, h = bh & 3;
    const bf16* Z = (const bf16*)(p.ws + WS_BIG); const float* MLS = (const float*)(p.ws + WS_MLS);
    float* UT = (float*)(p.ws + WS_UT); float* UN = (float*)(p.ws + WS_UN);
    LAS bf16* KT = (LAS bf16*)lds; LAS bf16* VT = KT + 4 * 64 * 72;
    const float* cw = p.ml_conv_w + (size_t)l * 4 * 512; const float* cb = p.ml_conv_b + (size_t)l * 512;
    __syncthreads();
    {
        const int tt = tid >> 1, hr = tid & 1, cl = tt >> 6, s = tt & 63, t = (ci * 4) * 64 + tt;
        const float wk = MLS[3 * MLN + bh * 4096 + t];
#pragma unroll 1
        for (int q8 = 0; q8 < 4; ++q8) {
            const int d0 = hr * 32 + q8 * 8; float y[8];
            ml_conv8(Z, cw, cb, b, t, 256 + h * 64 + d0, y);
            LAS bf16* dst = KT + (cl * 64 + d0) * 72 + s;
#pragma unroll
            for (int i = 0; i < 8; ++i) dst[i * 72] = (bf16)f2bf(y[i] * wk);
            const u32x4 v = *(const u32x4*)(Z + ((size_t)b * SEQ + t) * ZP + 1280 + h * 64 + d0);
            LAS bf16* vd = VT + (cl * 64 + d0) * 72 + s;
            vd[0] = (bf16)(v.x & 0xffffu); vd[72] = (bf16)(v.x >> 16); vd[144] = (bf16)(v.y & 0xffffu); vd[216] = (bf16)(v.y >> 16);
            vd[288] = (bf16)(v.z & 0xffffu); vd[360] = (bf16)(v.z >> 16); vd[432] = (bf16)(v.w & 0xffffu); vd[504] = (bf16)(v.w >> 16);
        }
    }
    __syncthreads();
    const int cl = wv >> 1, dh = wv & 1, c = ci * 4 + cl;
    f32x16 acc[2];
#pragma unroll
    for (int eb = 0; eb < 2; ++eb)
#pragma unroll
        for (int r = 0; r < 16; ++r) acc[eb][r] = 0.f;
#pragma unroll
    for (int s4 = 0; s4 < 4; ++s4) {
        const s16x8 bk = *(const LAS s16x8*)(KT + (cl * 64 + dh * 32 + r32) * 72 + 16 * s4 + 8 * half);
#pragma unroll
        for (int eb = 0; eb < 2; ++eb) {
            const s16x8 av = *(const LAS s16x8*)(VT + (cl * 64 + eb * 32 + r32) * 72 + 16 * s4 + 8 * half);
            acc[eb] = __builtin_amdgcn_mfma_f32_32x32x16_bf16(av, bk, acc[eb], 0, 0, 0);
        }
    }
    float* ut = UT + ((size_t)(bh * 64 + c) * 64) * 64;
#pragma unroll
    for (int eb = 0; eb < 2; ++eb)
#pragma unroll
        for (int r = 0; r < 16; ++r) { const int e = eb * 32 + 8 * (r >> 2) + 4 * half + (r & 3); ut[e * 64 + dh * 32 + r32] = acc[eb][r]; }
    {
        const LAS bf16* kr = KT + (cl * 64 + dh * 32 + r32) * 72 + half * 32; float sm = 0.f;
#pragma unroll
        for (int i = 0; i < 4; ++i) { const u32x4 x = *(const LAS u32x4*)(kr + 8 * i); sm += (bflo(x.x) + bfhi(x.x)) + (bflo(x.y) + bfhi(x.y)) + (bflo(x.z) + bfhi(x.z)) + (bflo(x.w) + bfhi(x.w)); }
        sm += __shfl_xor(sm, 32);
        if (half == 0) UN[(bh * 64 + c) * 64 + dh * 32 + r32] = sm;
    }
}
__device__ __forceinline__ void mlS_item(const Params& p, int bh, int wv) {
    const int tid = tid_fresh(wv);
    const float* UT = (const float*)(p.ws + WS_UT) + (size_t)bh * 64 * 4096; const float* UN = (const float*)(p.ws + WS_UN) + bh * 4096;
    bf16* CT = (bf16*)(p.ws + WS_CT) + (size_t)bh * 64 * 4096; float* NV = (float*)(p.ws + WS_NV) + bh * 4096; const float* DEC = (const float*)(p.ws + WS_DEC) + bh * 64;
    f32x4 s0 = (f32x4){0.f, 0.f, 0.f, 0.f}, s1 = s0; float ns = 0.f;
#pragma unroll 4
    for (int c = 0; c < 64; ++c) {
        const float dec = DEC[c];
        const f32x4 u0 = *(const f32x4*)(UT + (size_t)c * 4096 + tid * 8), u1 = *(const f32x4*)(UT + (size_t)c * 4096 + tid * 8 + 4);
        u32x4 w; w.x = pk2(s0[0], s0[1]); w.y = pk2(s0[2], s0[3]); w.z = pk2(s1[0], s1[1]); w.w = pk2(s1[2], s1[3]);
        *(u32x4*)(CT + (size_t)c * 4096 + tid * 8) = w;
        s0 = s0 * dec + u0; s1 = s1 * dec + u1;
        if (tid < 64) { NV[c * 64 + tid] = ns; ns = ns * dec + UN[c * 64 + tid]; }
    }
}
__device__ __forceinline__ void mlD_item(const Params& p, int l, int bh, int ci, LAS unsigned char* lds, int wv) {
    const int tid = tid_fresh(wv), lane = tid & 63, half = lane >> 5, r32 = lane & 31, b = bh >> 2, h = bh & 3;
    const bf16* Z = (const bf16*)(p.ws + WS_BIG); const float* MLS = (const float*)(p.ws + WS_MLS); bf16* O1 = (bf16*)(p.ws + WS_O + OB_STRIDE);
    LAS bf16* Qs = (LAS bf16*)lds; LAS bf16* Ks = Qs + 4 * 64 * 72; LAS bf16* VT = Ks + 4 * 64 * 72;
    const float* cw = p.ml_conv_w + (size_t)l * 4 * 512; const float* cb = p.ml_conv_b + (size_t)l * 512;
    __syncthreads();
    {
        const int tt = tid >> 1, hr = tid & 1, cl = tt >> 6, s = tt & 63, t = (ci * 4) * 64 + tt;
#pragma unroll 1
        for (int q8 = 0; q8 < 4; ++q8) {
            const int d0 = hr * 32 + q8 * 8; float y[8];
            ml_conv8(Z, cw, cb, b, t, h * 64 + d0, y);
            u32x4 w; w.x = pk2(y[0] * 0.125f, y[1] * 0.125f); w.y = pk2(y[2] * 0.125f, y[3] * 0.125f); w.z = pk2(y[4] * 0.125f, y[5] * 0.125f); w.w = pk2(y[6] * 0.125f, y[7] * 0.125f);
            *(LAS u32x4*)(Qs + (cl * 64 + s) * 72 + d0) = w;
            ml_conv8(Z, cw, cb, b, t, 256 + h * 64 + d0, y);
            w.x = pk2(y[0], y[1]); w.y = pk2(y[2], y[3]); w.z = pk2(y[4], y[5]); w.w = pk2(y[6], y[7]);
            *(LAS u32x4*)(Ks + (cl * 64 + s) * 72 + d0) = w;
            const u32x4 v = *(const u32x4*)(Z + ((size_t)b * SEQ + t) * ZP + 1280 + h * 64 + d0);
            LAS bf16* vd = VT + (cl * 64 + d0) * 72 + s;
            vd[0] = (bf16)(v.x & 0xffffu); vd[72] = (bf16)(v.x >> 16); vd[144] = (bf16)(v.y & 0xffffu); vd[216] = (bf16)(v.y >> 16);
            vd[288] = (bf16)(v.z & 0xffffu); vd[360] = (bf16)(v.z >> 16); vd[432] = (bf16)(v.w & 0xffffu); vd[504] = (bf16)(v.w >> 16);
        }
    }
    __syncthreads();
    const int cl = wv >> 1, th = wv & 1, c = ci * 4 + cl, tloc = th * 32 + r32, tseq = c * 64 + tloc;
    const int ti = bh * 4096 + tseq;
    const float bs_t = MLS[ti], mt_t = MLS[2 * MLN + ti], iw_t = MLS[4 * MLN + ti];
    s16x8 qf[4];
#pragma unroll
    for (int s4 = 0; s4 < 4; ++s4) qf[s4] = *(const LAS s16x8*)(Qs + (cl * 64 + tloc) * 72 + 16 * s4 + 8 * half);
    f32x16 oacc[2];
#pragma unroll
    for (int eb = 0; eb < 2; ++eb)
#pragma unroll
        for (int r = 0; r < 16; ++r) oacc[eb][r] = 0.f;
    const bf16* CT = (const bf16*)(p.ws + WS_CT) + (size_t)(bh * 64 + c) * 4096;
#pragma unroll
    for (int s4 = 0; s4 < 4; ++s4)
#pragma unroll
        for (int eb = 0; eb < 2; ++eb) { const s16x8 ac = *(const s16x8*)(CT + (eb * 32 + r32) * 64 + 16 * s4 + 8 * half);
            oacc[eb] = __builtin_amdgcn_mfma_f32_32x32x16_bf16(ac, qf[s4], oacc[eb], 0, 0, 0); }
#pragma unroll
    for (int eb = 0; eb < 2; ++eb)
#pragma unroll
        for (int r = 0; r < 16; ++r) oacc[eb][r] *= iw_t;
    float qn = 0.f;
    { const float* nvp = (const float*)(p.ws + WS_NV) + (bh * 64 + c) * 64;
#pragma unroll
      for (int s4 = 0; s4 < 4; ++s4) { const f32x4 n0 = *(const f32x4*)(nvp + 16 * s4 + 8 * half), n1 = *(const f32x4*)(nvp + 16 * s4 + 8 * half + 4);
          const u32x4 qq = __builtin_bit_cast(u32x4, qf[s4]);
          qn += bflo(qq.x) * n0[0] + bfhi(qq.x) * n0[1] + bflo(qq.y) * n0[2] + bfhi(qq.y) * n0[3] + bflo(qq.z) * n1[0] + bfhi(qq.z) * n1[1] + bflo(qq.w) * n1[2] + bfhi(qq.w) * n1[3]; } }
    qn += __shfl_xor(qn, 32);
    float rs = 0.f;
#pragma unroll
    for (int sb = 0; sb < 2; ++sb) {
        if (sb <= th) {
            f32x16 sacc;
#pragma unroll
            for (int r = 0; r < 16; ++r) sacc[r] = 0.f;
#pragma unroll
            for (int s4 = 0; s4 < 4; ++s4) { const s16x8 ak = *(const LAS s16x8*)(Ks + (cl * 64 + sb * 32 + r32) * 72 + 16 * s4 + 8 * half);
                sacc = __builtin_amdgcn_mfma_f32_32x32x16_bf16(ak, qf[s4], sacc, 0, 0, 0); }
            const float* ap = MLS + MLN + bh * 4096 + c * 64 + sb * 32 + 4 * half;
#pragma unroll
            for (int g = 0; g < 4; ++g) { const f32x4 av = *(const f32x4*)(ap + 8 * g);
#pragma unroll
                for (int i = 0; i < 4; ++i) { const int s = sb * 32 + 8 * g + 4 * half + i; const float v = (s <= tloc) ? sacc[4 * g + i] * __expf(bs_t + av[i] - mt_t) : 0.f; sacc[4 * g + i] = v; rs += v; } }
#pragma unroll
            for (int s2 = 0; s2 < 2; ++s2) {
                u32x4 w; w.x = pkbf(sacc[8 * s2], sacc[8 * s2 + 1]); w.y = pkbf(sacc[8 * s2 + 2], sacc[8 * s2 + 3]); w.z = pkbf(sacc[8 * s2 + 4], sacc[8 * s2 + 5]); w.w = pkbf(sacc[8 * s2 + 6], sacc[8 * s2 + 7]);
                const s16x8 pf = __builtin_bit_cast(s16x8, w);
#pragma unroll
                for (int eb = 0; eb < 2; ++eb) {
                    const LAS bf16* vr = VT + (cl * 64 + eb * 32 + r32) * 72 + sb * 32 + 16 * s2 + 4 * half;
                    const u32x2 v0 = *(const LAS u32x2*)vr, v1 = *(const LAS u32x2*)(vr + 8);
                    const u32x4 vv = (u32x4){v0.x, v0.y, v1.x, v1.y};
                    oacc[eb] = __builtin_amdgcn_mfma_f32_32x32x16_bf16(__builtin_bit_cast(s16x8, vv), pf, oacc[eb], 0, 0, 0);
                }
            }
        }
    }
    rs += __shfl_xor(rs, 32);
    const float den = iw_t * qn + rs;
    const float dn = 1.f / fmaxf(fabsf(den), __expf(-mt_t));
    float ss = 0.f;
#pragma unroll
    for (int eb = 0; eb < 2; ++eb)
#pragma unroll
        for (int r = 0; r < 16; ++r) { const float v = oacc[eb][r] * dn; oacc[eb][r] = v; ss = fmaf(v, v, ss); }
    ss += __shfl_xor(ss, 32);
    const float rr = 1.f / sqrtf(ss * (1.f / 64.f) + EPS);
    const size_t tok = (size_t)b * SEQ + tseq;
    const float* hg = p.ml_head_norm + l * 64;
#pragma unroll
    for (int eb = 0; eb < 2; ++eb)
#pragma unroll
        for (int g = 0; g < 4; ++g) { const int e0 = eb * 32 + 8 * g + 4 * half; const f32x4 gg = *(const f32x4*)(hg + e0);
            const u32x2 og = *(const u32x2*)(Z + tok * ZP + 1536 + h * 64 + e0);
            u32x2 w; w.x = pkbf(sigmoidf_(bflo(og.x)) * oacc[eb][4 * g] * rr * gg[0], sigmoidf_(bfhi(og.x)) * oacc[eb][4 * g + 1] * rr * gg[1]);
            w.y = pkbf(sigmoidf_(bflo(og.y)) * oacc[eb][4 * g + 2] * rr * gg[2], sigmoidf_(bfhi(og.y)) * oacc[eb][4 * g + 3] * rr * gg[3]);
            *(u32x2*)(O1 + tok * 256 + h * 64 + e0) = w; }
}
__device__ __forceinline__ float relu_(float x) { return __builtin_amdgcn_fmed3f(x, 0.f, __builtin_inff()); }
__device__ __forceinline__ unsigned key16(float s) { const float f = __builtin_amdgcn_fmed3f(floorf(fmaf(s, 512.f, 32768.f)), 0.f, 65535.f); return (unsigned)f; }
__device__ __forceinline__ unsigned mono_bits(float s) { s = (s == 0.f) ? 0.f : s; const unsigned u = __float_as_uint(s); return (u & 0x80000000u) ? ~u : (u | 0x80000000u); }
__device__ __forceinline__ void dsa_item(const Params& p, int lds_l, int b, int qt, LAS unsigned char* lds, int wv) {
    const int tid = tid_fresh(wv), lane = tid & 63, w = wv, half = lane >> 5, r32 = lane & 31;
    const bf16* Z = (const bf16*)(p.ws + WS_BIG); const float* ZS = (const float*)(p.ws + WS_ZS); const bf16* IK = (const bf16*)(p.ws + WS_IK); bf16* O3 = (bf16*)(p.ws + WS_O + 3 * OB_STRIDE);
    LAS unsigned* hist = (LAS unsigned*)lds + w * 1024;
    LAS unsigned* maskw = (LAS unsigned*)(lds + 32768);
    LAS bf16* KC = (LAS bf16*)(lds + 49152);
    LAS bf16* Kd = (LAS bf16*)(lds + 81920); LAS bf16* VTd = Kd + 64 * 72;
    const size_t tokb = (size_t)b * SEQ; const int tb = qt * 32 + 4 * w;
    const int ntiles = qt + 1, nkeys = ntiles * 32, nchunks = (ntiles + 15) >> 4;
    s16x8 aq0, aq1;
    { const bf16* ap = Z + (tokb + tb + (r32 >> 3)) * ZP + 2816 + (r32 & 7) * 32 + half * 8; aq0 = *(const s16x8*)ap; aq1 = *(const s16x8*)(ap + 16); }
    float wq[4][4];
#pragma unroll
    for (int g = 0; g < 4; ++g) { const f32x4 x = *(const f32x4*)(ZS + (tokb + tb + g) * ZSP + 160 + 4 * half); wq[g][0] = x[0]; wq[g][1] = x[1]; wq[g][2] = x[2]; wq[g][3] = x[3]; }
    unsigned tau[4], prefix[4]; int quota[4], krem[4], eqseen[4]; bool allsel[4];
    LAS unsigned* cand = (LAS unsigned*)(lds + 100352) + w * 1024;
    LAS unsigned* oflag = (LAS unsigned*)(lds + LDS_BYTES - 48);
    const unsigned lowmask = (1u << r32) - 1u;
#define DSA_SCORES(ktl, sc) do { const LAS bf16* kp_ = KC + ((ktl) * 32 + r32) * 32 + half * 8; \
        const s16x8 b0_ = *(const LAS s16x8*)kp_, b1_ = *(const LAS s16x8*)(kp_ + 16); f32x16 a_ = {0.f, 0.f, 0.f, 0.f, 0.f, 0.f, 0.f, 0.f, 0.f, 0.f, 0.f, 0.f, 0.f, 0.f, 0.f, 0.f}; \
        a_ = __builtin_amdgcn_mfma_f32_32x32x16_bf16(aq0, b0_, a_, 0, 0, 0); a_ = __builtin_amdgcn_mfma_f32_32x32x16_bf16(aq1, b1_, a_, 0, 0, 0); \
        _Pragma("unroll") for (int g_ = 0; g_ < 4; ++g_) { float pt_ = wq[g_][0] * relu_(a_[4 * g_]); pt_ = fmaf(wq[g_][1], relu_(a_[4 * g_ + 1]), pt_); \
            pt_ = fmaf(wq[g_][2], relu_(a_[4 * g_ + 2]), pt_); pt_ = fmaf(wq[g_][3], relu_(a_[4 * g_ + 3]), pt_); sc[g_] = pt_ + __shfl_xor(pt_, 32); } } while (0)
    int mode = (qt >= 8) ? 0 : 1;
#pragma unroll 1
    for (int attempt = 0; attempt < 2; ++attempt) {
        const int npass = (qt >= 8) ? (mode ? 4 : 2) : 0;
#pragma unroll
        for (int g = 0; g < 4; ++g) { tau[g] = 0u; prefix[g] = 0u; quota[g] = 1 << 30; krem[g] = 256; eqseen[g] = 0; allsel[g] = true; }
        if (tid == 0) *oflag = 0u;
#pragma unroll 1
        for (int pass = 0; pass <= npass; ++pass) {
            const bool comp = (pass == npass);
            const int shift = 8 * (npass - 1 - pass);
            if (!comp) {
#pragma unroll
                for (int i = 0; i < 4; ++i) *(LAS u32x4*)(hist + (i * 64 + lane) * 4) = (u32x4){0u, 0u, 0u, 0u};
            }
            const unsigned pfa = half ? prefix[2] : prefix[0], pfb = half ? prefix[3] : prefix[1];
            const int ta = tb + 2 * half, tbq = ta + 1;
            u32x4 pre[4];
#pragma unroll
            for (int i = 0; i < 4; ++i) { const int kb = (tid * 16 + i * 8192) >> 6; pre[i] = (kb < nkeys) ? *(const u32x4*)((const unsigned char*)(IK + tokb * 32) + tid * 16 + i * 8192) : (u32x4){0u, 0u, 0u, 0u}; }
#pragma unroll 1
            for (int ch = 0; ch < nchunks; ++ch) {
                __syncthreads();
#pragma unroll
                for (int i = 0; i < 4; ++i) *(LAS u32x4*)((LAS unsigned char*)KC + tid * 16 + i * 8192) = pre[i];
                __syncthreads();
                if (ch + 1 < nchunks) {
#pragma unroll
                    for (int i = 0; i < 4; ++i) { const int kb = (ch + 1) * 512 + ((tid * 16 + i * 8192) >> 6);
                        pre[i] = (kb < nkeys) ? *(const u32x4*)((const unsigned char*)(IK + (tokb + (size_t)(ch + 1) * 512) * 32) + tid * 16 + i * 8192) : (u32x4){0u, 0u, 0u, 0u}; }
                }
                const int nt = min(16, ntiles - ch * 16);
                if (!comp) {
#pragma unroll 2
                    for (int ktl = 0; ktl < nt; ++ktl) {
                        float sc[4]; DSA_SCORES(ktl, sc);
                        const int key = (ch * 16 + ktl) * 32 + r32;
                        const float sa = half ? sc[2] : sc[0], sb = half ? sc[3] : sc[1];
                        const unsigned ma = mode ? mono_bits(sa) : key16(sa), mb = mode ? mono_bits(sb) : key16(sb);
                        const bool oka = (key <= ta) && (pass == 0 || (ma >> (shift + 8)) == pfa);
                        const bool okb = (key <= tbq) && (pass == 0 || (mb >> (shift + 8)) == pfb);
                        if (oka) __hip_atomic_fetch_add(hist + (2 * half) * 256 + ((ma >> shift) & 255u), 1u, __ATOMIC_RELAXED, __HIP_MEMORY_SCOPE_WORKGROUP);
                        if (okb) __hip_atomic_fetch_add(hist + (2 * half + 1) * 256 + ((mb >> shift) & 255u), 1u, __ATOMIC_RELAXED, __HIP_MEMORY_SCOPE_WORKGROUP);
                    }
                } else {
#pragma unroll 1
                    for (int ktl = 0; ktl < nt; ++ktl) {
                        float sc[4]; DSA_SCORES(ktl, sc);
                        const int key = (ch * 16 + ktl) * 32 + r32;
#pragma unroll
                        for (int g = 0; g < 4; ++g) {
                            const unsigned mex = mono_bits(sc[g]); const unsigned m = mode ? mex : key16(sc[g]); const bool valid = key <= tb + g;
                            const bool eq = valid && (m == tau[g]);
                            const unsigned beq = (unsigned)__ballot(eq);
                            const int rank = eqseen[g] + __popc(beq & lowmask);
                            const bool takeeq = mode ? (rank < quota[g]) : allsel[g];
                            const bool sel = valid && ((m > tau[g]) || (eq && takeeq));
                            const unsigned bsel = (unsigned)__ballot(sel);
                            if (lane == 0) maskw[(4 * w + g) * 128 + ch * 16 + ktl] = bsel;
                            if (mode == 0 && !allsel[g] && eq && half == 0 && rank < 128) { cand[(g * 128 + rank) * 2] = mex; cand[(g * 128 + rank) * 2 + 1] = (unsigned)key; }
                            eqseen[g] += __popc(beq);
                        }
                    }
                }
            }
            if (!comp) {
                LDS_WAIT();
#pragma unroll
                for (int g = 0; g < 4; ++g) {
                    const u32x4 cv = *(const LAS u32x4*)(hist + g * 256 + lane * 4);
                    const int c0 = (int)cv.x, c1 = (int)cv.y, c2 = (int)cv.z, c3 = (int)cv.w, tot = c0 + c1 + c2 + c3;
                    int v = tot;
#pragma unroll
                    for (int d = 1; d < 64; d <<= 1) { const int n = __shfl_down(v, d); if (lane + d < 64) v += n; }
                    const int a3 = v - tot, a2 = a3 + c3, a1 = a2 + c2, a0 = a1 + c1; const int k = krem[g];
                    int fb = -1, fa = 0, fc = 0;
                    if (a3 < k && a3 + c3 >= k) { fb = 3; fa = a3; fc = c3; }
                    else if (a2 < k && a2 + c2 >= k) { fb = 2; fa = a2; fc = c2; }
                    else if (a1 < k && a1 + c1 >= k) { fb = 1; fa = a1; fc = c1; }
                    else if (a0 < k && a0 + c0 >= k) { fb = 0; fa = a0; fc = c0; }
                    const unsigned long long mk = __ballot(fb >= 0);
                    const int src = (int)__builtin_ctzll(mk | (1ull << 63));
                    const int bin = __shfl(4 * lane + fb, src), above = __shfl(fa, src), cnt = __shfl(fc, src);
                    prefix[g] = (prefix[g] << 8) | (unsigned)bin; krem[g] = k - above;
                    if (pass == npass - 1) { tau[g] = prefix[g]; quota[g] = krem[g]; allsel[g] = (cnt == krem[g]); }
                }
            }
        }
        if (mode == 0 && npass) {
            LDS_WAIT();
#pragma unroll
            for (int g = 0; g < 4; ++g) {
                if (!allsel[g]) {
                    const int n = eqseen[g], need = quota[g];
                    if (n > 128) { if (lane == 0) *oflag = 1u; }
                    else {
#pragma unroll 1
                        for (int i0 = 0; i0 < n; i0 += 64) {
                            const int i = i0 + lane; const bool act = i < n;
                            const unsigned mi = act ? cand[(g * 128 + i) * 2] : 0u, ki = act ? cand[(g * 128 + i) * 2 + 1] : 0u; int rank = 0;
#pragma unroll 1
                            for (int j = 0; j < n; ++j) { const unsigned mj = cand[(g * 128 + j) * 2], kj = cand[(g * 128 + j) * 2 + 1]; rank += ((mj > mi) || (mj == mi && kj < ki)) ? 1 : 0; }
                            if (act && rank < need) __hip_atomic_fetch_or(maskw + (4 * w + g) * 128 + (ki >> 5), 1u << (ki & 31u), __ATOMIC_RELAXED, __HIP_MEMORY_SCOPE_WORKGROUP);
                        }
                    }
                }
            }
        }
        __syncthreads();
        const unsigned of = *oflag;
        __syncthreads();
        if (mode == 0 && of != 0u) { mode = 1; continue; }
        break;
    }
    __syncthreads();
    {
        const float* sgn = p.dsa_qk_norm + lds_l * 128; float gqm = 0.f, gkm = 0.f;
#pragma unroll 2
        for (int i = 0; i < 64; ++i) { gqm = fmaxf(gqm, fabsf(sgn[i])); gkm = fmaxf(gkm, fabsf(sgn[64 + i])); }
        const float coff = 8.f * gqm * gkm;
        const int cb = w & 3, ksp = w >> 2, ql = 8 * cb + (r32 >> 2), hh = r32 & 3;
        s16x8 qf[4];
        { const bf16* qp = Z + (tokb + qt * 32 + ql) * ZP + 2560 + hh * 64 + 8 * half;
#pragma unroll
          for (int s4 = 0; s4 < 4; ++s4) qf[s4] = *(const s16x8*)(qp + 16 * s4); }
        f32x16 oacc[2];
#pragma unroll
        for (int db = 0; db < 2; ++db)
#pragma unroll
            for (int r = 0; r < 16; ++r) oacc[db][r] = 0.f;
        float lsum = 0.f;
        const int nT = (ntiles + 1) >> 1;
        const int skey = tid >> 3, sseg = tid & 7;
        const float* sgp = ZS + (tokb + skey) * ZSP + sseg * 16;
        f32x4 pr[4];
#pragma unroll
        for (int i = 0; i < 4; ++i) pr[i] = *(const f32x4*)(sgp + 4 * i);
#pragma unroll 1
        for (int tT = 0; tT < nT; ++tT) {
            __syncthreads();
            if (sseg < 4) {
                u32x4 w0, w1; w0.x = pkbf(pr[0][0], pr[0][1]); w0.y = pkbf(pr[0][2], pr[0][3]); w0.z = pkbf(pr[1][0], pr[1][1]); w0.w = pkbf(pr[1][2], pr[1][3]);
                w1.x = pkbf(pr[2][0], pr[2][1]); w1.y = pkbf(pr[2][2], pr[2][3]); w1.z = pkbf(pr[3][0], pr[3][1]); w1.w = pkbf(pr[3][2], pr[3][3]);
                *(LAS u32x4*)(Kd + skey * 72 + sseg * 16) = w0; *(LAS u32x4*)(Kd + skey * 72 + sseg * 16 + 8) = w1;
            } else {
                LAS bf16* vd = VTd + ((sseg - 4) * 16) * 72 + skey;
#pragma unroll
                for (int i = 0; i < 4; ++i) { const unsigned a0 = pkbf(pr[i][0], pr[i][1]), a1 = pkbf(pr[i][2], pr[i][3]);
                    vd[(4 * i) * 72] = (bf16)(a0 & 0xffffu); vd[(4 * i + 1) * 72] = (bf16)(a0 >> 16); vd[(4 * i + 2) * 72] = (bf16)(a1 & 0xffffu); vd[(4 * i + 3) * 72] = (bf16)(a1 >> 16); }
            }
            __syncthreads();
            if (tT + 1 < nT) {
#pragma unroll
                for (int i = 0; i < 4; ++i) pr[i] = *(const f32x4*)(sgp + (size_t)(tT + 1) * 64 * ZSP + 4 * i);
            }
            const int st = 2 * tT + ksp;
            if (st < ntiles) {
                const unsigned mw = maskw[ql * 128 + st];
                f32x16 sacc;
#pragma unroll
                for (int r = 0; r < 16; ++r) sacc[r] = 0.f;
#pragma unroll
                for (int s4 = 0; s4 < 4; ++s4) { const s16x8 ak = *(const LAS s16x8*)(Kd + (32 * ksp + r32) * 72 + 16 * s4 + 8 * half);
                    sacc = __builtin_amdgcn_mfma_f32_32x32x16_bf16(ak, qf[s4], sacc, 0, 0, 0); }
#pragma unroll
                for (int r = 0; r < 16; ++r) { const int kbit = 8 * (r >> 2) + 4 * half + (r & 3); const float pe = ((mw >> kbit) & 1u) ? __expf(sacc[r] - coff) : 0.f; sacc[r] = pe; lsum += pe; }
#pragma unroll
                for (int s2 = 0; s2 < 2; ++s2) {
                    u32x4 wp; wp.x = pkbf(sacc[8 * s2], sacc[8 * s2 + 1]); wp.y = pkbf(sacc[8 * s2 + 2], sacc[8 * s2 + 3]); wp.z = pkbf(sacc[8 * s2 + 4], sacc[8 * s2 + 5]); wp.w = pkbf(sacc[8 * s2 + 6], sacc[8 * s2 + 7]);
                    const s16x8 pf = __builtin_bit_cast(s16x8, wp);
#pragma unroll
                    for (int db = 0; db < 2; ++db) {
                        const LAS bf16* vr = VTd + (db * 32 + r32) * 72 + 32 * ksp + 16 * s2 + 4 * half;
                        const u32x2 v0 = *(const LAS u32x2*)vr, v1 = *(const LAS u32x2*)(vr + 8);
                        const u32x4 vv = (u32x4){v0.x, v0.y, v1.x, v1.y};
                        oacc[db] = __builtin_amdgcn_mfma_f32_32x32x16_bf16(__builtin_bit_cast(s16x8, vv), pf, oacc[db], 0, 0, 0);
                    }
                }
            }
        }
        lsum += __shfl_xor(lsum, 32);
        __syncthreads();
        LAS float* xch = (LAS float*)(lds + 49152) + (w & 3) * (33 * 64);
        if (ksp == 1) {
#pragma unroll
            for (int db = 0; db < 2; ++db)
#pragma unroll
                for (int r = 0; r < 16; ++r) xch[(db * 16 + r) * 64 + lane] = oacc[db][r];
            xch[32 * 64 + lane] = lsum;
        }
        __syncthreads();
        if (ksp == 0) {
            const float is = 1.f / (lsum + xch[32 * 64 + lane]);
            bf16* orow = O3 + (tokb + qt * 32 + ql) * 256 + hh * 64;
#pragma unroll
            for (int db = 0; db < 2; ++db)
#pragma unroll
                for (int g = 0; g < 4; ++g) { const int d0 = db * 32 + 8 * g + 4 * half;
                    const float x0 = (oacc[db][4 * g] + xch[(db * 16 + 4 * g) * 64 + lane]) * is, x1 = (oacc[db][4 * g + 1] + xch[(db * 16 + 4 * g + 1) * 64 + lane]) * is;
                    const float x2 = (oacc[db][4 * g + 2] + xch[(db * 16 + 4 * g + 2) * 64 + lane]) * is, x3 = (oacc[db][4 * g + 3] + xch[(db * 16 + 4 * g + 3) * 64 + lane]) * is;
                    u32x2 wo; wo.x = pkbf(x0, x1); wo.y = pkbf(x2, x3); *(u32x2*)(orow + d0) = wo; }
        }
    }
#undef DSA_SCORES
    __syncthreads();
}

constexpr int Q_ML = 32, Q_DIFF = 512, Q_DSA = 1024, Q_SB = 256, Q_TOTAL = Q_ML + Q_DIFF + Q_DSA + Q_SB;
__device__ __forceinline__ Params load_params() {
#if defined(__HIP_DEVICE_COMPILE__)
    const __attribute__((address_space(4))) Params* pp = (const __attribute__((address_space(4))) Params*)__builtin_amdgcn_kernarg_segment_ptr();
    asm volatile("" : "+s"(pp));
    Params r;
    r.x = pp->x; r.pos = pp->pos; r.ffn1_norm = pp->ffn1_norm; r.ffn1_gu = pp->ffn1_gu; r.ffn1_down = pp->ffn1_down; r.mix_norm = pp->mix_norm; r.w_in = pp->w_in; r.diff_qk_norm = pp->diff_qk_norm;
    r.diff_lambda = pp->diff_lambda; r.diff_head_norm = pp->diff_head_norm; r.ml_conv_w = pp->ml_conv_w; r.ml_conv_b = pp->ml_conv_b; r.ml_gate_bias = pp->ml_gate_bias; r.ml_head_norm = pp->ml_head_norm;
    r.dsa_qk_norm = pp->dsa_qk_norm; r.w_branch = pp->w_branch; r.w_out = pp->w_out; r.ffn2_norm = pp->ffn2_norm; r.ffn2_gu = pp->ffn2_gu; r.ffn2_down = pp->ffn2_down; r.out = pp->out; r.ws = pp->ws;
    return r;
#else
    return Params{};
#endif
}
__device__ __forceinline__ int next_item(unsigned* ctr, LAS int* slot, int wv) {
    __syncthreads();
    if (tid_fresh(wv) == 0) *slot = (int)atomicAdd(ctr, 1u);
    __syncthreads();
    return *slot;
}
__device__ __forceinline__ void mixer_phase1(int l, LAS unsigned char* lds, int wv, int co = 0) {
    LAS int* slot = (LAS int*)(lds + LDS_BYTES - 64);
    { const Params p = load_params(); unsigned* ctr = (unsigned*)(p.ws + WS_CTL) + 64 * (4 * l + 0 + co);
      for (;;) { const int it = next_item(ctr, slot, wv); if (it >= Q_DIFF) break; diffm_item(p, l, it & 31, 15 - (it >> 5), lds, wv); } }
    { const Params p = load_params(); unsigned* ctr = (unsigned*)(p.ws + WS_CTL) + 64 * (4 * l + 1 + co);
      for (;;) { const int it = next_item(ctr, slot, wv); if (it >= 512) break; mlB_item(p, l, it & 31, it >> 5, lds, wv); } }
}
__device__ __forceinline__ void mixer_phase2(int l, LAS unsigned char* lds, int wv, int co = 0) {
    LAS int* slot = (LAS int*)(lds + LDS_BYTES - 64);
    { const Params p = load_params(); unsigned* ctr = (unsigned*)(p.ws + WS_CTL) + 64 * (4 * l + 2 + co);
      for (;;) { const int it = next_item(ctr, slot, wv); if (it >= 32 + Q_DSA) break;
          if (it < 32) mlS_item(p, it, wv); else { const int i = it - 32; dsa_item(p, l, i & 7, 127 - (i >> 3), lds, wv); } } }
}
__device__ __forceinline__ void mixer_phase3(int l, LAS unsigned char* lds, int wv, int co = 0) {
    LAS int* slot = (LAS int*)(lds + LDS_BYTES - 64);
    { const Params p = load_params(); unsigned* ctr = (unsigned*)(p.ws + WS_CTL) + 64 * (4 * l + 3 + co);
      for (;;) { const int it = next_item(ctr, slot, wv); if (it >= 512) break; mlD_item(p, l, it & 31, it >> 5, lds, wv); } }
    { const Params p = load_params(); unsigned* ctr = (unsigned*)(p.ws + WS_CTL) + 64 * (8 + l + co);
      for (;;) { const int it = next_item(ctr, slot, wv); if (it >= Q_SB) break; sb_item(p, it >> 3, it & 7, lds, wv); } }
}

#define XB_TMO      128
#define XB_XCNT(j)  (256  + 64 * (j))
#define XB_XSUB(j)  (1280 + 64 * (j))
#define XB_XGEN(j)  (2304 + 64 * (j))
#define XB_TOP      3328
#define XB_TOPGEN   3392
#define XCD_BAR_WORDS 3456
#define XB_SPIN_CAP (1u << 20)
constexpr int CW_BAR = 8192;
__device__ __forceinline__ unsigned xb_ld(unsigned* p)              { return __hip_atomic_load(p, __ATOMIC_RELAXED, __HIP_MEMORY_SCOPE_AGENT); }
__device__ __forceinline__ unsigned xb_add(unsigned* p, unsigned v) { return __hip_atomic_fetch_add(p, v, __ATOMIC_RELAXED, __HIP_MEMORY_SCOPE_AGENT); }
__device__ __forceinline__ unsigned xb_xcc_id() { return (unsigned)__builtin_amdgcn_s_getreg((3 << 11) | 20) & 0xFu; }
#define XB_SPIN(cond, bar) do { unsigned _sp = 0; while (cond) { __builtin_amdgcn_s_sleep(1); \
    if ((++_sp & 255u) == 0u) { if (xb_ld(&(bar)[XB_TMO])) break; if (_sp > XB_SPIN_CAP) { atomicAdd(&(bar)[XB_TMO], 1u); break; } } } } while (0)
__device__ __forceinline__ void xcd_post(int wv) {
    const Params p = load_params(); unsigned* bar = (unsigned*)(p.ws + WS_CTL) + CW_BAR;
    if (tid_fresh(wv) == 0) (void)xb_add(&bar[XB_XCNT(xb_xcc_id())], 1u);
}
__device__ __forceinline__ void xcd_barrier_complete(unsigned* bar, unsigned x, unsigned& nloc, unsigned& nx) {
    const unsigned G = gridDim.x * gridDim.y * gridDim.z;
    unsigned sum, cnt, mine, sp = 0u;
    for (;;) {
        sum = 0u; cnt = 0u; mine = 0u;
#pragma unroll
        for (unsigned j = 0; j < 16; ++j) { const unsigned c = xb_ld(&bar[XB_XCNT(j)]); sum += c; cnt += (c > 0u) ? 1u : 0u; mine = (j == x) ? c : mine; }
        if (sum == G) break;
        __builtin_amdgcn_s_sleep(1);
        if ((++sp & 255u) == 0u) { if (xb_ld(&bar[XB_TMO])) break; if (sp > XB_SPIN_CAP) { atomicAdd(&bar[XB_TMO], 1u); break; } }
    }
    nloc = mine > 0u ? mine : 1u; nx = cnt > 0u ? cnt : 1u;
}
__device__ __forceinline__ void gsync(LAS unsigned char* lds, int wv) {
    asm volatile("s_waitcnt vmcnt(0)" ::: "memory");
    __syncthreads();
    if (tid_fresh(wv) == 0) {
        const Params p = load_params(); unsigned* bar = (unsigned*)(p.ws + WS_CTL) + CW_BAR;
        volatile LAS unsigned* st = (volatile LAS unsigned*)(lds + LDS_BYTES - 32);
        const unsigned x = xb_xcc_id();
        __builtin_amdgcn_s_waitcnt(0);
        unsigned nloc = st[0], nx = st[1];
        if (nloc == 0u) { xcd_barrier_complete(bar, x, nloc, nx); st[0] = nloc; st[1] = nx; }
        const unsigned old = xb_add(&bar[XB_XSUB(x)], 1u);
        const unsigned gen = old / nloc;
        if (old + 1u == (gen + 1u) * nloc) {
            __builtin_amdgcn_fence(__ATOMIC_RELEASE, "agent");
            asm volatile("s_waitcnt vmcnt(0)" ::: "memory");
            const unsigned og = xb_add(&bar[XB_TOP], 1u);
            const unsigned tg = og / nx;
            if (og + 1u == (tg + 1u) * nx) xb_add(&bar[XB_TOPGEN], 1u);
            else XB_SPIN(xb_ld(&bar[XB_TOPGEN]) == tg, bar);
            __builtin_amdgcn_fence(__ATOMIC_ACQUIRE, "agent");
            xb_add(&bar[XB_XGEN(x)], 1u);
            asm volatile("s_waitcnt vmcnt(0)" ::: "memory");
        } else {
            XB_SPIN(xb_ld(&bar[XB_XGEN(x)]) == gen, bar);
            __builtin_amdgcn_fence(__ATOMIC_ACQUIRE, "agent");
            asm volatile("s_waitcnt vmcnt(0)" ::: "memory");
        }
    }
    __syncthreads();
}

#define PH_LOCALS const Params p = load_params(); const int tid = tid_fresh(wv), lane = tid & 63, wave = tid >> 6; const int gw = (int)blockIdx.x * NWAVES + wave, ngw = (int)gridDim.x * NWAVES; \
    (void)lane; (void)gw; (void)ngw; bf16* HN = (bf16*)(p.ws + WS_HN); bf16* BIGB = (bf16*)(p.ws + WS_BIG); (void)HN; (void)BIGB;
template <int l> __device__ __forceinline__ void layer_body(cg::grid_group& grid, LAS unsigned char* lds, const int wv) {
        { PH_LOCALS const unsigned char* wl = p.ws + WS_W + (size_t)l * WL_STRIDE; EpiSwiglu E{BIGB}; run_gemm(lds, HN, (const bf16*)(wl + WL_GU1), T, 2 * FF, D, E, wv); }
        gsync(lds, wv);
#if PROBE_DUP & 8
        { PH_LOCALS const unsigned char* wl = p.ws + WS_W + (size_t)l * WL_STRIDE; EpiSwiglu E{BIGB}; run_gemm(lds, HN, (const bf16*)(wl + WL_GU1), T, 2 * FF, D, E, wv); }
        gsync(lds, wv);
#endif
        { PH_LOCALS const unsigned char* wl = p.ws + WS_W + (size_t)l * WL_STRIDE; EpiResid E{l == 0 ? p.x : p.out, p.out, 0.5f}; run_gemm(lds, BIGB, (const bf16*)(wl + WL_D1), T, D, FF, E, wv); }
        gsync(lds, wv);
        { PH_LOCALS rms_rows(p.out, p.mix_norm + l * D, HN, gw, ngw, lane); }
        gsync(lds, wv);
        { PH_LOCALS const unsigned char* wl = p.ws + WS_W + (size_t)l * WL_STRIDE; EpiZ E{BIGB, (float*)(p.ws + WS_ZS)}; run_gemm(lds, HN, (const bf16*)(wl + WL_INA), T, 3328, D, E, wv); }
        gsync(lds, wv);
        { PH_LOCALS if (gw < 32) ml_prepass(p, l, gw, lane); prep_phase(p, l, gw, ngw, lane); }
        gsync(lds, wv);
        mixer_phase1(l, lds, wv);
#if PROBE_DUP & 1
        gsync(lds, wv); mixer_phase1(l, lds, wv, 16);
#endif
        gsync(lds, wv);
        mixer_phase2(l, lds, wv);
#if PROBE_DUP & 2
        gsync(lds, wv); mixer_phase2(l, lds, wv, 16);
#endif
        gsync(lds, wv);
        mixer_phase3(l, lds, wv);
#if PROBE_DUP & 4
        gsync(lds, wv); mixer_phase3(l, lds, wv, 16);
#endif
        gsync(lds, wv);
#pragma unroll 1
        for (int b = 0; b < 4; ++b) {
            { PH_LOCALS const unsigned char* wl = p.ws + WS_W + (size_t)l * WL_STRIDE; EpiSig E{BIGB}; run_gemm(lds, HN, (const bf16*)(wl + WL_G) + (size_t)b * D * D, T, D, D, E, wv); }
            gsync(lds, wv);
            { PH_LOCALS const unsigned char* wl = p.ws + WS_W + (size_t)l * WL_STRIDE; EpiGate E{BIGB, (float*)(p.ws + WS_BIG + 64 * MiB), HN, b == 0 ? 0 : (b == 3 ? 2 : 1)};
              run_gemm(lds, (const bf16*)(p.ws + WS_O + b * OB_STRIDE), (const bf16*)(wl + WL_BR) + (size_t)b * D * 256, T, D, 256, E, wv); }
            gsync(lds, wv);
        }
        { PH_LOCALS const unsigned char* wl = p.ws + WS_W + (size_t)l * WL_STRIDE; EpiResid E{p.out, p.out, 1.0f}; run_gemm(lds, HN, (const bf16*)(wl + WL_OUT), T, D, D, E, wv); }
        gsync(lds, wv);
        { PH_LOCALS rms_rows(p.out, p.ffn2_norm + l * D, HN, gw, ngw, lane); }
        gsync(lds, wv);
        { PH_LOCALS const unsigned char* wl = p.ws + WS_W + (size_t)l * WL_STRIDE; EpiSwiglu E{BIGB}; run_gemm(lds, HN, (const bf16*)(wl + WL_GU2), T, 2 * FF, D, E, wv); }
        gsync(lds, wv);
#if PROBE_DUP & 8
        { PH_LOCALS const unsigned char* wl = p.ws + WS_W + (size_t)l * WL_STRIDE; EpiSwiglu E{BIGB}; run_gemm(lds, HN, (const bf16*)(wl + WL_GU2), T, 2 * FF, D, E, wv); }
        gsync(lds, wv);
#endif
        { PH_LOCALS const unsigned char* wl = p.ws + WS_W + (size_t)l * WL_STRIDE; EpiResid E{p.out, p.out, 0.5f}; run_gemm(lds, BIGB, (const bf16*)(wl + WL_D2), T, D, FF, E, wv); }
        if (l + 1 < DEPTH) {
            gsync(lds, wv);
            { PH_LOCALS rms_rows(p.out, p.ffn1_norm + (l + 1) * D, HN, gw, ngw, lane); }
            gsync(lds, wv);
        }
    }

__global__ void __launch_bounds__(NTHR, 2) hybrid_fwd(Params p_unused) {
    extern __shared__ __attribute__((aligned(16))) unsigned char lds_raw[];
    LAS unsigned char* lds = (LAS unsigned char*)lds_raw;
    cg::grid_group grid = cg::this_grid();
    const int wv = __builtin_amdgcn_readfirstlane((int)threadIdx.x >> 6);
    {
        PH_LOCALS
        SegRun R; R.base = 0; R.gw = gw; R.ngw = ngw; R.lane = lane; R.scr = (LAS float*)(lds + wave * 8704);
        for (int l = 0; l < DEPTH; ++l) convert_weights(p, l, R);
        if (blockIdx.x == 0 && tid < 64) ((unsigned*)(p.ws + WS_CTL))[64 * tid] = 0u;
        if (blockIdx.x == 0) for (int i = tid; i < XCD_BAR_WORDS; i += NTHR) ((unsigned*)(p.ws + WS_CTL))[CW_BAR + i] = 0u;
        if (tid < 8) ((LAS unsigned*)(lds + LDS_BYTES - 32))[tid] = 0u;
        rms_rows(p.x, p.ffn1_norm, HN, gw, ngw, lane);
    }
    grid.sync();
    xcd_post(wv);
    layer_body<0>(grid, lds, wv);
    layer_body<1>(grid, lds, wv);
}

extern "C" void kernel_launch(void* const* d_in, const int* in_sizes, int n_in, void* d_out, int out_size, void* d_ws, size_t ws_size, hipStream_t stream) {
    static int grid = 0;
    if (grid == 0) {
        if (n_in != 20 || out_size != T * D || ws_size < WS_END2) { fprintf(stderr, "kernel_launch: unexpected shapes (n_in %d out %d ws %zu)\n", n_in, out_size, ws_size); grid = -1; return; }
        int dev = 0, cus = 0, per_cu = 0;
        hipGetDevice(&dev); hipDeviceGetAttribute(&cus, hipDeviceAttributeMultiprocessorCount, dev);
        hipFuncSetAttribute((const void*)hybrid_fwd, hipFuncAttributeMaxDynamicSharedMemorySize, LDS_BYTES);
        hipOccupancyMaxActiveBlocksPerMultiprocessor(&per_cu, (const void*)hybrid_fwd, NTHR, LDS_BYTES);
        if (per_cu < 1) { fprintf(stderr, "kernel_launch: occupancy query says %d\n", per_cu); per_cu = 1; }
        (void)hipGetLastError();
        grid = cus * 1;
    }
    if (grid < 0) return;
    Params p{};
    p.x = (const float*)d_in[0]; p.pos = (const int*)d_in[1];
    p.ffn1_norm = (const float*)d_in[2]; p.ffn1_gu = (const float*)d_in[3]; p.ffn1_down = (const float*)d_in[4]; p.mix_norm = (const float*)d_in[5]; p.w_in = (const float*)d_in[6];
    p.diff_qk_norm = (const float*)d_in[7]; p.diff_lambda = (const float*)d_in[8]; p.diff_head_norm = (const float*)d_in[9]; p.ml_conv_w = (const float*)d_in[10]; p.ml_conv_b = (const float*)d_in[11];
    p.ml_gate_bias = (const float*)d_in[12]; p.ml_head_norm = (const float*)d_in[13]; p.dsa_qk_norm = (const float*)d_in[14]; p.w_branch = (const float*)d_in[15]; p.w_out = (const float*)d_in[16];
    p.ffn2_norm = (const float*)d_in[17]; p.ffn2_gu = (const float*)d_in[18]; p.ffn2_down = (const float*)d_in[19];
    p.out = (float*)d_out; p.ws = (unsigned char*)d_ws;
    void* args[] = {&p};
    hipError_t e = hipLaunchCooperativeKernel((const void*)hybrid_fwd, dim3(grid), dim3(NTHR), args, LDS_BYTES, stream);
    if (e != hipSuccess) fprintf(stderr, "cooperative launch failed: %s (grid %d)\n", hipGetErrorString(e), grid);
}
```

Measured before the change: 7.488 ms.

## Fold RMSNorm into GEMM epilogues via deferred row scaling and atomic sum-of-squares

Folds the RMSNorm gains into the pre-transposed weights and replaces the standalone rms_rows phases. Residual epilogues now also write a bf16 copy of x and accumulate per-row sum-of-squares with fixed-point 64-bit atomics. Consumer GEMM epilogues then scale by the row rstd. It also merges the sigmoid-gate GEMMs two branches at a time (N=2D) and keeps the gated branch sum in bf16, dropping the fp32 accumulator. This removes several grid syncs and full passes over activations, at the cost of atomics, fixed-point rounding and bf16 accumulation precision.

Measured after the change: 7.441 ms. No clear change (-0.6%).

```diff
diff --git a/kernel.hip b/kernel.hip
--- a/kernel.hip
+++ b/kernel.hip
@@ -202,22 +202,40 @@
 #define LDS_WAIT() asm volatile("s_waitcnt lgkmcnt(0)" ::: "memory")
 __device__ __forceinline__ float sigmoidf_(float x) { return 1.f / (1.f + __expf(-x)); }
 
+__device__ __forceinline__ Params load_params() {
+#if defined(__HIP_DEVICE_COMPILE__)
+    const __attribute__((address_space(4))) Params* pp = (const __attribute__((address_space(4))) Params*)__builtin_amdgcn_kernarg_segment_ptr();
+    asm volatile("" : "+s"(pp));
+    Params r;
+    r.x = pp->x; r.pos = pp->pos; r.ffn1_norm = pp->ffn1_norm; r.ffn1_gu = pp->ffn1_gu; r.ffn1_down = pp->ffn1_down; r.mix_norm = pp->mix_norm; r.w_in = pp->w_in; r.diff_qk_norm = pp->diff_qk_norm;
+    r.diff_lambda = pp->diff_lambda; r.diff_head_norm = pp->diff_head_norm; r.ml_conv_w = pp->ml_conv_w; r.ml_conv_b = pp->ml_conv_b; r.ml_gate_bias = pp->ml_gate_bias; r.ml_head_norm = pp->ml_head_norm;
+    r.dsa_qk_norm = pp->dsa_qk_norm; r.w_branch = pp->w_branch; r.w_out = pp->w_out; r.ffn2_norm = pp->ffn2_norm; r.ffn2_gu = pp->ffn2_gu; r.ffn2_down = pp->ffn2_down; r.out = pp->out; r.ws = pp->ws;
+    return r;
+#else
+    return Params{};
+#endif
+}
+typedef unsigned long long u64_t;
+__device__ __forceinline__ u64_t* rs_ptr(const Params& p, int idx) { return (u64_t*)(p.ws + (idx < 3 ? (WS_CTL + 131072) : (105 * MiB))) + (size_t)(idx % 3) * T; }
+__device__ __forceinline__ float row_rstd(const u64_t* rs, int row) { return 1.f / sqrtf((float)rs[row] * (1.f / (16777216.f * D)) + EPS); }
 struct EpiSwiglu {
     static constexpr bool PERM = true, AFTER_DRAIN = false;
-    bf16* O;
+    int rsi;
     __device__ __forceinline__ void operator()(const f32x4 (&acc)[2][2][4][2], const pg8::Unit& u, int wr, int wc, int fr_in, int fq_in) const {
         const int ln_ = lane_fresh(); const int fr = ln_ & 15, fq = ln_ >> 4; (void)fr_in; (void)fq_in;
+        const Params p = load_params(); bf16* O = (bf16*)(p.ws + WS_BIG); const u64_t* rs = rs_ptr(p, rsi);
         const int row0 = u.pm * 256 + wr * 64 + fr, col0 = u.pn * 128 + wc * 32 + 8 * fq;
 #pragma unroll
         for (int ai = 0; ai < 2; ++ai)
 #pragma unroll
             for (int m = 0; m < 4; ++m) {
-                bf16* rowp = O + (size_t)(row0 + ai * 128 + m * 16) * FF + col0;
+                const int row = row0 + ai * 128 + m * 16; const float rr = row_rstd(rs, row);
+                bf16* rowp = O + (size_t)row * FF + col0;
                 float r[8];
 #pragma unroll
                 for (int n = 0; n < 2; ++n)
 #pragma unroll
-                    for (int j = 0; j < 4; ++j) { const float g = acc[ai][0][m][n][j], uu = acc[ai][1][m][n][j]; r[4 * n + j] = g * sigmoidf_(g) * uu; }
+                    for (int j = 0; j < 4; ++j) { const float g = acc[ai][0][m][n][j] * rr, uu = acc[ai][1][m][n][j] * rr; r[4 * n + j] = g * sigmoidf_(g) * uu; }
                 u32x4 w; w.x = pk2(r[0], r[1]); w.y = pk2(r[2], r[3]); w.z = pk2(r[4], r[5]); w.w = pk2(r[6], r[7]);
                 *(u32x4*)rowp = w;
             }
@@ -225,36 +243,43 @@
 };
 struct EpiResid {
     static constexpr bool PERM = true, AFTER_DRAIN = false;
-    const float* base; float* out; float scale;
+    int base_is_x; float scale; int rsi;
     __device__ __forceinline__ void operator()(const f32x4 (&acc)[2][2][4][2], const pg8::Unit& u, int wr, int wc, int fr_in, int fq_in) const {
         const int ln_ = lane_fresh(); const int fr = ln_ & 15, fq = ln_ >> 4; (void)fr_in; (void)fq_in;
+        const Params p = load_params(); const float* base = base_is_x ? p.x : p.out; float* out = p.out; bf16* XB = (rsi >= 0) ? (bf16*)(p.ws + WS_HN) : (bf16*)nullptr; u64_t* rs = rs_ptr(p, rsi >= 0 ? rsi : 0);
         const int row0 = u.pm * 256 + wr * 64 + fr, col0 = u.pn * 256 + wc * 32 + 8 * fq;
 #pragma unroll
         for (int ai = 0; ai < 2; ++ai)
 #pragma unroll
             for (int m = 0; m < 4; ++m) {
-                const size_t ro = (size_t)(row0 + ai * 128 + m * 16) * D + col0;
-#pragma unroll
-                for (int bj = 0; bj < 2; ++bj)
-#pragma unroll
-                    for (int n = 0; n < 2; ++n) { const f32x4 b = *(const f32x4*)(base + ro + bj * 128 + 4 * n); *(f32x4*)(out + ro + bj * 128 + 4 * n) = b + acc[ai][bj][m][n] * scale; }
+                const int row = row0 + ai * 128 + m * 16; const size_t ro = (size_t)row * D + col0; float ss = 0.f;
+#pragma unroll
+                for (int bj = 0; bj < 2; ++bj) {
+                    const f32x4 v0 = *(const f32x4*)(base + ro + bj * 128) + acc[ai][bj][m][0] * scale, v1 = *(const f32x4*)(base + ro + bj * 128 + 4) + acc[ai][bj][m][1] * scale;
+                    *(f32x4*)(out + ro + bj * 128) = v0; *(f32x4*)(out + ro + bj * 128 + 4) = v1;
+                    if (XB) { u32x4 w; w.x = pk2(v0[0], v0[1]); w.y = pk2(v0[2], v0[3]); w.z = pk2(v1[0], v1[1]); w.w = pk2(v1[2], v1[3]); *(u32x4*)(XB + ro + bj * 128) = w;
+                        ss += (v0[0] * v0[0] + v0[1] * v0[1]) + (v0[2] * v0[2] + v0[3] * v0[3]) + (v1[0] * v1[0] + v1[1] * v1[1]) + (v1[2] * v1[2] + v1[3] * v1[3]); }
+                }
+                if (XB) { ss += __shfl_xor(ss, 16); ss += __shfl_xor(ss, 32); if (fq == 0) atomicAdd(rs + row, (u64_t)(ss * 16777216.f)); }
             }
     }
 };
 struct EpiZ {
     static constexpr bool PERM = true, AFTER_DRAIN = false;
-    bf16* Z; float* ZS;
+    int rsi;
     __device__ __forceinline__ void operator()(const f32x4 (&acc)[2][2][4][2], const pg8::Unit& u, int wr, int wc, int fr_in, int fq_in) const {
         const int ln_ = lane_fresh(); const int fr = ln_ & 15, fq = ln_ >> 4; (void)fr_in; (void)fq_in;
+        const Params p = load_params(); bf16* Z = (bf16*)(p.ws + WS_BIG); float* ZS = (float*)(p.ws + WS_ZS); const u64_t* rs = rs_ptr(p, rsi);
         const int row0 = u.pm * 256 + wr * 64 + fr, cw = wc * 32 + 8 * fq;
         if (u.pn < 12) {
 #pragma unroll
             for (int ai = 0; ai < 2; ++ai)
 #pragma unroll
                 for (int m = 0; m < 4; ++m) {
-                    bf16* rowp = Z + (size_t)(row0 + ai * 128 + m * 16) * ZP + u.pn * 256 + cw;
-#pragma unroll
-                    for (int bj = 0; bj < 2; ++bj) { const f32x4 v0 = acc[ai][bj][m][0], v1 = acc[ai][bj][m][1];
+                    const int row = row0 + ai * 128 + m * 16; const float rr = row_rstd(rs, row);
+                    bf16* rowp = Z + (size_t)row * ZP + u.pn * 256 + cw;
+#pragma unroll
+                    for (int bj = 0; bj < 2; ++bj) { const f32x4 v0 = acc[ai][bj][m][0] * rr, v1 = acc[ai][bj][m][1] * rr;
                         u32x4 w; w.x = pk2(v0[0], v0[1]); w.y = pk2(v0[2], v0[3]); w.z = pk2(v1[0], v1[1]); w.w = pk2(v1[2], v1[3]);
                         *(u32x4*)(rowp + bj * 128) = w; }
                 }
@@ -263,28 +288,31 @@
             for (int ai = 0; ai < 2; ++ai)
 #pragma unroll
                 for (int m = 0; m < 4; ++m) {
-                    float* rowp = ZS + (size_t)(row0 + ai * 128 + m * 16) * ZSP + cw;
+                    const int row = row0 + ai * 128 + m * 16; const float rr = row_rstd(rs, row);
+                    float* rowp = ZS + (size_t)row * ZSP + cw;
 #pragma unroll
                     for (int bj = 0; bj < 2; ++bj)
 #pragma unroll
-                        for (int n = 0; n < 2; ++n) *(f32x4*)(rowp + bj * 128 + 4 * n) = acc[ai][bj][m][n];
+                        for (int n = 0; n < 2; ++n) *(f32x4*)(rowp + bj * 128 + 4 * n) = acc[ai][bj][m][n] * rr;
                 }
         }
     }
 };
 struct EpiSig {
     static constexpr bool PERM = true, AFTER_DRAIN = false;
-    bf16* SG;
+    int rsi;
     __device__ __forceinline__ void operator()(const f32x4 (&acc)[2][2][4][2], const pg8::Unit& u, int wr, int wc, int fr_in, int fq_in) const {
         const int ln_ = lane_fresh(); const int fr = ln_ & 15, fq = ln_ >> 4; (void)fr_in; (void)fq_in;
+        const Params p = load_params(); bf16* SG = (bf16*)(p.ws + WS_BIG); const u64_t* rs = rs_ptr(p, rsi);
         const int row0 = u.pm * 256 + wr * 64 + fr, col0 = u.pn * 256 + wc * 32 + 8 * fq;
 #pragma unroll
         for (int ai = 0; ai < 2; ++ai)
 #pragma unroll
             for (int m = 0; m < 4; ++m) {
-                bf16* rowp = SG + (size_t)(row0 + ai * 128 + m * 16) * D + col0;
-#pragma unroll
-                for (int bj = 0; bj < 2; ++bj) { const f32x4 v0 = acc[ai][bj][m][0], v1 = acc[ai][bj][m][1];
+                const int row = row0 + ai * 128 + m * 16; const float rr = row_rstd(rs, row);
+                bf16* rowp = SG + (size_t)row * (2 * D) + col0;
+#pragma unroll
+                for (int bj = 0; bj < 2; ++bj) { const f32x4 v0 = acc[ai][bj][m][0] * rr, v1 = acc[ai][bj][m][1] * rr;
                     u32x4 w; w.x = pk2(sigmoidf_(v0[0]), sigmoidf_(v0[1])); w.y = pk2(sigmoidf_(v0[2]), sigmoidf_(v0[3]));
                     w.z = pk2(sigmoidf_(v1[0]), sigmoidf_(v1[1])); w.w = pk2(sigmoidf_(v1[2]), sigmoidf_(v1[3]));
                     *(u32x4*)(rowp + bj * 128) = w; }
@@ -293,24 +321,23 @@
 };
 struct EpiGate {
     static constexpr bool PERM = true, AFTER_DRAIN = false;
-    const bf16* SG; float* YF; bf16* YB; int mode;
+    int sgoff; int first;
     __device__ __forceinline__ void operator()(const f32x4 (&acc)[2][2][4][2], const pg8::Unit& u, int wr, int wc, int fr_in, int fq_in) const {
         const int ln_ = lane_fresh(); const int fr = ln_ & 15, fq = ln_ >> 4; (void)fr_in; (void)fq_in;
+        const Params p = load_params(); const bf16* SG = (const bf16*)(p.ws + WS_BIG); bf16* YB = (bf16*)(p.ws + WS_BIG + 128 * MiB);
         const int row0 = u.pm * 256 + wr * 64 + fr, col0 = u.pn * 256 + wc * 32 + 8 * fq;
 #pragma unroll
         for (int ai = 0; ai < 2; ++ai)
 #pragma unroll
             for (int m = 0; m < 4; ++m) {
-                const size_t ro = (size_t)(row0 + ai * 128 + m * 16) * D + col0;
+                const int row = row0 + ai * 128 + m * 16; const size_t ro = (size_t)row * D + col0, so = (size_t)row * (2 * D) + sgoff + col0;
 #pragma unroll
                 for (int bj = 0; bj < 2; ++bj) {
-                    const u32x4 sg = *(const u32x4*)(SG + ro + bj * 128);
-                    f32x4 g0 = (f32x4){bflo(sg.x), bfhi(sg.x), bflo(sg.y), bfhi(sg.y)}, g1 = (f32x4){bflo(sg.z), bfhi(sg.z), bflo(sg.w), bfhi(sg.w)};
-                    f32x4 v0 = g0 * acc[ai][bj][m][0], v1 = g1 * acc[ai][bj][m][1];
-                    float* yp = YF + ro + bj * 128;
-                    if (mode != 0) { v0 = v0 + *(const f32x4*)yp; v1 = v1 + *(const f32x4*)(yp + 4); }
-                    if (mode != 2) { *(f32x4*)yp = v0; *(f32x4*)(yp + 4) = v1; }
-                    else { u32x4 w; w.x = pk2(v0[0], v0[1]); w.y = pk2(v0[2], v0[3]); w.z = pk2(v1[0], v1[1]); w.w = pk2(v1[2], v1[3]); *(u32x4*)(YB + ro + bj * 128) = w; }
+                    const u32x4 sg = *(const u32x4*)(SG + so + bj * 128);
+                    f32x4 v0 = (f32x4){bflo(sg.x), bfhi(sg.x), bflo(sg.y), bfhi(sg.y)} * acc[ai][bj][m][0], v1 = (f32x4){bflo(sg.z), bfhi(sg.z), bflo(sg.w), bfhi(sg.w)} * acc[ai][bj][m][1];
+                    if (!first) { const u32x4 y = *(const u32x4*)(YB + ro + bj * 128);
+                        v0 = v0 + (f32x4){bflo(y.x), bfhi(y.x), bflo(y.y), bfhi(y.y)}; v1 = v1 + (f32x4){bflo(y.z), bfhi(y.z), bflo(y.w), bfhi(y.w)}; }
+                    u32x4 w; w.x = pk2(v0[0], v0[1]); w.y = pk2(v0[2], v0[3]); w.z = pk2(v1[0], v1[1]); w.w = pk2(v1[2], v1[3]); *(u32x4*)(YB + ro + bj * 128) = w;
                 }
             }
     }
@@ -322,10 +349,10 @@
     pg8::gemm_phase<Epi, pg8::StaticOrder, true, true>((PG8_LAS unsigned char*)lds, g, S, E, wv);
 }
 
-__device__ __forceinline__ void tr_item(const float* W, int K, int srcN, int c0, int nv, bf16* WT, int r0, int k0, LAS float* scr, int lane) {
+__device__ __forceinline__ void tr_item(const float* W, int K, int srcN, int c0, int nv, bf16* WT, int r0, int k0, LAS float* scr, int lane, const float* gain) {
     const int c = lane & 31;
 #pragma unroll 8
-    for (int i = 0; i < 32; ++i) { const int kk = 2 * i + (lane >> 5); scr[kk * 33 + c] = (c < nv) ? W[(size_t)(k0 + kk) * srcN + c0 + c] : 0.f; }
+    for (int i = 0; i < 32; ++i) { const int kk = 2 * i + (lane >> 5); scr[kk * 33 + c] = (c < nv) ? W[(size_t)(k0 + kk) * srcN + c0 + c] * (gain ? gain[k0 + kk] : 1.f) : 0.f; }
     LDS_WAIT();
     const int c8 = lane & 7;
 #pragma unroll
@@ -335,51 +362,50 @@
     LDS_WAIT();
 }
 struct SegRun { int base, gw, ngw, lane; LAS float* scr; };
-__device__ __forceinline__ void run_seg(SegRun& R, const float* W, int K, int srcN, int c0, int ncols, bf16* WT, int r0) {
+__device__ __forceinline__ void run_seg(SegRun& R, const float* W, int K, int srcN, int c0, int ncols, bf16* WT, int r0, const float* gain = nullptr) {
     const int nblk = (ncols + 31) >> 5, nitems = (K >> 6) * nblk;
     int first = (R.gw - (R.base % R.ngw) + R.ngw) % R.ngw;
     for (int it = first; it < nitems; it += R.ngw) { const int kb = it / nblk, nb = it - kb * nblk; const int nv = min(32, ncols - nb * 32);
-        tr_item(W, K, srcN, c0 + nb * 32, nv, WT, r0 + nb * 32, kb * 64, R.scr, R.lane); }
+        tr_item(W, K, srcN, c0 + nb * 32, nv, WT, r0 + nb * 32, kb * 64, R.scr, R.lane, gain); }
     R.base += nitems;
 }
 __device__ __forceinline__ void convert_weights(const Params& p, int l, SegRun& R) {
     unsigned char* wl = p.ws + WS_W + (size_t)l * WL_STRIDE;
     for (int f = 0; f < 2; ++f) {
         const float* gu = (f ? p.ffn2_gu : p.ffn1_gu) + (size_t)l * D * 2 * FF; bf16* gut = (bf16*)(wl + (f ? WL_GU2 : WL_GU1));
-        for (int sg = 0; sg < 44; ++sg) run_seg(R, gu, D, 2 * FF, sg * 128, 128, gut, (sg % 22) * 256 + (sg / 22) * 128);
+        const float* gn = (f ? p.ffn2_norm : p.ffn1_norm) + l * D;
+        for (int sg = 0; sg < 44; ++sg) run_seg(R, gu, D, 2 * FF, sg * 128, 128, gut, (sg % 22) * 256 + (sg / 22) * 128, gn);
         const float* dn = (f ? p.ffn2_down : p.ffn1_down) + (size_t)l * FF * D; bf16* dnt = (bf16*)(wl + (f ? WL_D2 : WL_D1));
         run_seg(R, dn, FF, D, 0, D, dnt, 0);
     }
     const float* wi = p.w_in + (size_t)l * D * NIN; bf16* ina = (bf16*)(wl + WL_INA);
-    run_seg(R, wi, D, NIN, 0, 768, ina, 0);
-    run_seg(R, wi, D, NIN, 768, 512, ina, 768);
-    run_seg(R, wi, D, NIN, 1280, 256, ina, 1280);
-    run_seg(R, wi, D, NIN, 1544, 256, ina, 1536);
-    run_seg(R, wi, D, NIN, 1800, 768, ina, 1792);
-    run_seg(R, wi, D, NIN, 2568, 256, ina, 2560);
-    run_seg(R, wi, D, NIN, 2952, 256, ina, 2816);
-    run_seg(R, wi, D, NIN, 2824, 128, ina, 3072);
-    run_seg(R, wi, D, NIN, 3208, 40, ina, 3200);
-    run_seg(R, wi, D, NIN, 1536, 8, ina, 3240);
-    run_seg(R, wi, D, NIN, 3248, 4096, (bf16*)(wl + WL_G), 0);
+    run_seg(R, wi, D, NIN, 0, 768, ina, 0, p.mix_norm + l * D);
+    run_seg(R, wi, D, NIN, 768, 512, ina, 768, p.mix_norm + l * D);
+    run_seg(R, wi, D, NIN, 1280, 256, ina, 1280, p.mix_norm + l * D);
+    run_seg(R, wi, D, NIN, 1544, 256, ina, 1536, p.mix_norm + l * D);
+    run_seg(R, wi, D, NIN, 1800, 768, ina, 1792, p.mix_norm + l * D);
+    run_seg(R, wi, D, NIN, 2568, 256, ina, 2560, p.mix_norm + l * D);
+    run_seg(R, wi, D, NIN, 2952, 256, ina, 2816, p.mix_norm + l * D);
+    run_seg(R, wi, D, NIN, 2824, 128, ina, 3072, p.mix_norm + l * D);
+    run_seg(R, wi, D, NIN, 3208, 40, ina, 3200, p.mix_norm + l * D);
+    run_seg(R, wi, D, NIN, 1536, 8, ina, 3240, p.mix_norm + l * D);
+    run_seg(R, wi, D, NIN, 3248, 4096, (bf16*)(wl + WL_G), 0, p.mix_norm + l * D);
     for (int b = 0; b < 4; ++b) run_seg(R, p.w_branch + ((size_t)l * 4 + b) * 256 * D, 256, D, 0, D, (bf16*)(wl + WL_BR) + (size_t)b * D * 256, 0);
     run_seg(R, p.w_out + (size_t)l * D * D, D, D, 0, D, (bf16*)(wl + WL_OUT), 0);
     for (int i = R.gw * 64 + R.lane; i < 80 * 128; i += R.ngw * 64) *((u32x4*)(ina + (size_t)3248 * D) + i) = (u32x4){0u, 0u, 0u, 0u};
 }
 
-__device__ __forceinline__ void rms_rows(const float* X, const float* g, bf16* HN, int gw, int ngw, int lane) {
-    f32x4 gv[4];
-#pragma unroll
-    for (int j = 0; j < 4; ++j) gv[j] = ((const f32x4*)g)[lane + 64 * j];
+__device__ __forceinline__ void xb_rows(const float* X, bf16* XB, u64_t* rs, int gw, int ngw, int lane) {
     for (int m = gw; m < T; m += ngw) {
         const f32x4* xr = (const f32x4*)(X + (size_t)m * D) + lane;
         f32x4 v[4]; float s = 0.f;
 #pragma unroll
         for (int j = 0; j < 4; ++j) { v[j] = xr[64 * j]; s += (v[j].x * v[j].x + v[j].y * v[j].y) + (v[j].z * v[j].z + v[j].w * v[j].w); }
-        const float r = 1.f / sqrtf(wave_sum(s) * (1.f / D) + EPS);
-        unsigned long long* o8 = (unsigned long long*)(HN + (size_t)m * D) + lane;
-#pragma unroll
-        for (int j = 0; j < 4; ++j) { const f32x4 y = v[j] * r * gv[j]; o8[64 * j] = (unsigned long long)pk2(y.x, y.y) | ((unsigned long long)pk2(y.z, y.w) << 32); }
+        s = wave_sum(s);
+        unsigned long long* o8 = (unsigned long long*)(XB + (size_t)m * D) + lane;
+#pragma unroll
+        for (int j = 0; j < 4; ++j) o8[64 * j] = (unsigned long long)pk2(v[j].x, v[j].y) | ((unsigned long long)pk2(v[j].z, v[j].w) << 32);
+        if (lane == 0) rs[m] = (u64_t)(s * 16777216.f);
     }
 }
 
@@ -1262,19 +1288,6 @@
 }
 
 constexpr int Q_ML = 32, Q_DIFF = 512, Q_DSA = 1024, Q_SB = 256, Q_TOTAL = Q_ML + Q_DIFF + Q_DSA + Q_SB;
-__device__ __forceinline__ Params load_params() {
-#if defined(__HIP_DEVICE_COMPILE__)
-    const __attribute__((address_space(4))) Params* pp = (const __attribute__((address_space(4))) Params*)__builtin_amdgcn_kernarg_segment_ptr();
-    asm volatile("" : "+s"(pp));
-    Params r;
-    r.x = pp->x; r.pos = pp->pos; r.ffn1_norm = pp->ffn1_norm; r.ffn1_gu = pp->ffn1_gu; r.ffn1_down = pp->ffn1_down; r.mix_norm = pp->mix_norm; r.w_in = pp->w_in; r.diff_qk_norm = pp->diff_qk_norm;
-    r.diff_lambda = pp->diff_lambda; r.diff_head_norm = pp->diff_head_norm; r.ml_conv_w = pp->ml_conv_w; r.ml_conv_b = pp->ml_conv_b; r.ml_gate_bias = pp->ml_gate_bias; r.ml_head_norm = pp->ml_head_norm;
-    r.dsa_qk_norm = pp->dsa_qk_norm; r.w_branch = pp->w_branch; r.w_out = pp->w_out; r.ffn2_norm = pp->ffn2_norm; r.ffn2_gu = pp->ffn2_gu; r.ffn2_down = pp->ffn2_down; r.out = pp->out; r.ws = pp->ws;
-    return r;
-#else
-    return Params{};
-#endif
-}
 __device__ __forceinline__ int next_item(unsigned* ctr, LAS int* slot, int wv) {
     __syncthreads();
     if (tid_fresh(wv) == 0) *slot = (int)atomicAdd(ctr, 1u);
@@ -1367,59 +1380,38 @@
 #define PH_LOCALS const Params p = load_params(); const int tid = tid_fresh(wv), lane = tid & 63, wave = tid >> 6; const int gw = (int)blockIdx.x * NWAVES + wave, ngw = (int)gridDim.x * NWAVES; \
     (void)lane; (void)gw; (void)ngw; bf16* HN = (bf16*)(p.ws + WS_HN); bf16* BIGB = (bf16*)(p.ws + WS_BIG); (void)HN; (void)BIGB;
 template <int l> __device__ __forceinline__ void layer_body(cg::grid_group& grid, LAS unsigned char* lds, const int wv) {
-        { PH_LOCALS const unsigned char* wl = p.ws + WS_W + (size_t)l * WL_STRIDE; EpiSwiglu E{BIGB}; run_gemm(lds, HN, (const bf16*)(wl + WL_GU1), T, 2 * FF, D, E, wv); }
+        { PH_LOCALS const unsigned char* wl = p.ws + WS_W + (size_t)l * WL_STRIDE; EpiSwiglu E{l * 3 + 0}; run_gemm(lds, HN, (const bf16*)(wl + WL_GU1), T, 2 * FF, D, E, wv); }
         gsync(lds, wv);
-#if PROBE_DUP & 8
-        { PH_LOCALS const unsigned char* wl = p.ws + WS_W + (size_t)l * WL_STRIDE; EpiSwiglu E{BIGB}; run_gemm(lds, HN, (const bf16*)(wl + WL_GU1), T, 2 * FF, D, E, wv); }
+        { PH_LOCALS const unsigned char* wl = p.ws + WS_W + (size_t)l * WL_STRIDE; EpiResid E{l == 0 ? 1 : 0, 0.5f, l * 3 + 1}; run_gemm(lds, BIGB, (const bf16*)(wl + WL_D1), T, D, FF, E, wv); }
         gsync(lds, wv);
-#endif
-        { PH_LOCALS const unsigned char* wl = p.ws + WS_W + (size_t)l * WL_STRIDE; EpiResid E{l == 0 ? p.x : p.out, p.out, 0.5f}; run_gemm(lds, BIGB, (const bf16*)(wl + WL_D1), T, D, FF, E, wv); }
-        gsync(lds, wv);
-        { PH_LOCALS rms_rows(p.out, p.mix_norm + l * D, HN, gw, ngw, lane); }
-        gsync(lds, wv);
-        { PH_LOCALS const unsigned char* wl = p.ws + WS_W + (size_t)l * WL_STRIDE; EpiZ E{BIGB, (float*)(p.ws + WS_ZS)}; run_gemm(lds, HN, (const bf16*)(wl + WL_INA), T, 3328, D, E, wv); }
+        { PH_LOCALS const unsigned char* wl = p.ws + WS_W + (size_t)l * WL_STRIDE; EpiZ E{l * 3 + 1}; run_gemm(lds, HN, (const bf16*)(wl + WL_INA), T, 3328, D, E, wv); }
         gsync(lds, wv);
         { PH_LOCALS if (gw < 32) ml_prepass(p, l, gw, lane); prep_phase(p, l, gw, ngw, lane); }
         gsync(lds, wv);
         mixer_phase1(l, lds, wv);
-#if PROBE_DUP & 1
-        gsync(lds, wv); mixer_phase1(l, lds, wv, 16);
-#endif
         gsync(lds, wv);
         mixer_phase2(l, lds, wv);
-#if PROBE_DUP & 2
-        gsync(lds, wv); mixer_phase2(l, lds, wv, 16);
-#endif
         gsync(lds, wv);
         mixer_phase3(l, lds, wv);
-#if PROBE_DUP & 4
-        gsync(lds, wv); mixer_phase3(l, lds, wv, 16);
-#endif
         gsync(lds, wv);
 #pragma unroll 1
-        for (int b = 0; b < 4; ++b) {
-            { PH_LOCALS const unsigned char* wl = p.ws + WS_W + (size_t)l * WL_STRIDE; EpiSig E{BIGB}; run_gemm(lds, HN, (const bf16*)(wl + WL_G) + (size_t)b * D * D, T, D, D, E, wv); }
+        for (int hb = 0; hb < 2; ++hb) {
+            { PH_LOCALS const unsigned char* wl = p.ws + WS_W + (size_t)l * WL_STRIDE; EpiSig E{l * 3 + 1}; run_gemm(lds, HN, (const bf16*)(wl + WL_G) + (size_t)hb * 2 * D * D, T, 2 * D, D, E, wv); }
             gsync(lds, wv);
-            { PH_LOCALS const unsigned char* wl = p.ws + WS_W + (size_t)l * WL_STRIDE; EpiGate E{BIGB, (float*)(p.ws + WS_BIG + 64 * MiB), HN, b == 0 ? 0 : (b == 3 ? 2 : 1)};
-              run_gemm(lds, (const bf16*)(p.ws + WS_O + b * OB_STRIDE), (const bf16*)(wl + WL_BR) + (size_t)b * D * 256, T, D, 256, E, wv); }
+#pragma unroll 1
+            for (int bb = 0; bb < 2; ++bb) {
+                PH_LOCALS const unsigned char* wl = p.ws + WS_W + (size_t)l * WL_STRIDE; const int b = hb * 2 + bb;
+                EpiGate E{bb * D, b == 0 ? 1 : 0};
+                run_gemm(lds, (const bf16*)(p.ws + WS_O + b * OB_STRIDE), (const bf16*)(wl + WL_BR) + (size_t)b * D * 256, T, D, 256, E, wv);
+            }
             gsync(lds, wv);
         }
-        { PH_LOCALS const unsigned char* wl = p.ws + WS_W + (size_t)l * WL_STRIDE; EpiResid E{p.out, p.out, 1.0f}; run_gemm(lds, HN, (const bf16*)(wl + WL_OUT), T, D, D, E, wv); }
+        { PH_LOCALS const unsigned char* wl = p.ws + WS_W + (size_t)l * WL_STRIDE; EpiResid E{0, 1.0f, l * 3 + 2}; run_gemm(lds, (const bf16*)(p.ws + WS_BIG + 128 * MiB), (const bf16*)(wl + WL_OUT), T, D, D, E, wv); }
         gsync(lds, wv);
-        { PH_LOCALS rms_rows(p.out, p.ffn2_norm + l * D, HN, gw, ngw, lane); }
+        { PH_LOCALS const unsigned char* wl = p.ws + WS_W + (size_t)l * WL_STRIDE; EpiSwiglu E{l * 3 + 2}; run_gemm(lds, HN, (const bf16*)(wl + WL_GU2), T, 2 * FF, D, E, wv); }
         gsync(lds, wv);
-        { PH_LOCALS const unsigned char* wl = p.ws + WS_W + (size_t)l * WL_STRIDE; EpiSwiglu E{BIGB}; run_gemm(lds, HN, (const bf16*)(wl + WL_GU2), T, 2 * FF, D, E, wv); }
-        gsync(lds, wv);
-#if PROBE_DUP & 8
-        { PH_LOCALS const unsigned char* wl = p.ws + WS_W + (size_t)l * WL_STRIDE; EpiSwiglu E{BIGB}; run_gemm(lds, HN, (const bf16*)(wl + WL_GU2), T, 2 * FF, D, E, wv); }
-        gsync(lds, wv);
-#endif
-        { PH_LOCALS const unsigned char* wl = p.ws + WS_W + (size_t)l * WL_STRIDE; EpiResid E{p.out, p.out, 0.5f}; run_gemm(lds, BIGB, (const bf16*)(wl + WL_D2), T, D, FF, E, wv); }
-        if (l + 1 < DEPTH) {
-            gsync(lds, wv);
-            { PH_LOCALS rms_rows(p.out, p.ffn1_norm + (l + 1) * D, HN, gw, ngw, lane); }
-            gsync(lds, wv);
-        }
+        { PH_LOCALS const unsigned char* wl = p.ws + WS_W + (size_t)l * WL_STRIDE; EpiResid E{0, 0.5f, (l + 1 < DEPTH) ? (l + 1) * 3 : -1}; run_gemm(lds, BIGB, (const bf16*)(wl + WL_D2), T, D, FF, E, wv); }
+        if (l + 1 < DEPTH) gsync(lds, wv);
     }
 
 __global__ void __launch_bounds__(NTHR, 2) hybrid_fwd(Params p_unused) {
@@ -1434,7 +1426,8 @@
         if (blockIdx.x == 0 && tid < 64) ((unsigned*)(p.ws + WS_CTL))[64 * tid] = 0u;
         if (blockIdx.x == 0) for (int i = tid; i < XCD_BAR_WORDS; i += NTHR) ((unsigned*)(p.ws + WS_CTL))[CW_BAR + i] = 0u;
         if (tid < 8) ((LAS unsigned*)(lds + LDS_BYTES - 32))[tid] = 0u;
-        rms_rows(p.x, p.ffn1_norm, HN, gw, ngw, lane);
+        for (int i = gw * 64 + lane; i < 5 * T; i += ngw * 64) { const int a_ = 1 + i / T; rs_ptr(p, a_)[i % T] = 0ull; }
+        xb_rows(p.x, HN, rs_ptr(p, 0), gw, ngw, lane);
     }
     grid.sync();
     xcd_post(wv);
```
